# Kernel tuning notes

Measured on AMD Instinct MI355X. Metric: run time of the kernel, lower is better.

## Reference

```python
"""One inference step (DEPTH layers) of a Hymba-style hybrid decoder with adaLN conditioning.

Each layer: x += gate(c) * W_out[ NSA(h) * silu(z_a) ++ ShortConv(h) * silu(z_c) ],
h = RMSNorm(x) * (1 + scale(c)) + shift(c), where ONE combined input projection W_in
produces every head group's inputs (NSA q, three K/V pairs and branch gates; conv h, B, C;
the two SiLU gate paths). A final RMSNorm follows the stack.
NSA = compressed-block + gathered top-k selected-block + sliding-window attention (GQA),
combined by sigmoid gates, with a shared T5 relative-position bias (32 buckets per head).
ShortConv = B * causal_depthwise_conv3(C * h).

Inputs: x_prompt (BATCH, SEQ, D_MODEL), x_sample (DEC_BATCH, DEC_SEQ, D_MODEL),
  cache_{k,v}_{cmp,slc} (DEPTH, N_POOL, PAGE_SIZE, N_KV, HEAD_DIM)   paged, past K/V
  cache_{k,v}_win (DEPTH, DEC_BATCH, min(WINDOW, PAST_LEN), N_KV, HEAD_DIM)  window buffer
  state_conv (DEPTH, DEC_BATCH, CONV_W-1, D_CONV)   last conv-input rows
  page_table (DEC_BATCH, PAST_LEN // PAGE_SIZE) int32, c_prompt (BATCH, D_MODEL),
  c_sample (DEC_BATCH, D_MODEL), then weights.
Output tuple:
  y_prompt (BATCH, SEQ, D_MODEL), y_sample (DEC_BATCH, DEC_SEQ, D_MODEL),
  prompt: k_cmp, v_cmp, k_slc, v_slc (DEPTH, BATCH, SEQ, N_KV, HEAD_DIM),
          k_win, v_win (DEPTH, BATCH, min(WINDOW, SEQ), N_KV, HEAD_DIM),
          conv (DEPTH, BATCH, CONV_W-1, D_CONV),
  sample: k_cmp, v_cmp, k_slc, v_slc (DEPTH, DEC_BATCH, DEC_SEQ, N_KV, HEAD_DIM) new rows,
          k_win, v_win (DEPTH, DEC_BATCH, min(WINDOW, PAST_LEN), N_KV, HEAD_DIM) updated buffers,
          conv (DEPTH, DEC_BATCH, CONV_W-1, D_CONV) updated buffer.
"""
import math
import jax, jax.numpy as jnp
from jax import lax
import numpy as np

D_MODEL = 1024
BATCH = 4
SEQ = 8192
DEPTH = 1
DEC_BATCH = 32
DEC_SEQ = 4
PAST_LEN = 16384
PAGE_SIZE = 128

EXPAND = 2
D_MIX = EXPAND * D_MODEL
D_ATTN = D_MIX // 2
D_CONV = D_MIX - D_ATTN
HEAD_DIM = 64
N_HEADS = D_ATTN // HEAD_DIM
N_KV = 2
HPG = N_HEADS // N_KV
D_KV = N_KV * HEAD_DIM
BLK = 64
N_SEL = 16
WINDOW = 512
CMP_HID = 2 * HEAD_DIM
CONV_W = 3
N_BUCKETS = 32
MAX_DIST = 128
Q_BLOCK = 128
EPS = 1e-6
NEG = -1e30
PROJ_SIZES = (D_ATTN, D_KV, D_KV, D_KV, D_KV, D_KV, D_KV, 3 * N_HEADS, D_CONV, D_CONV, D_CONV, D_MIX)
D_IN = sum(PROJ_SIZES)


def rmsnorm(x, g):
    xf = x.astype(jnp.float32)
    y = xf * lax.rsqrt(jnp.mean(xf * xf, axis=-1, keepdims=True) + EPS)
    return (y * g.astype(jnp.float32)).astype(x.dtype)


def t5_bucket(dist):
    n = jnp.maximum(dist, 0)
    max_exact = N_BUCKETS // 2
    nf = jnp.maximum(n, max_exact).astype(jnp.float32)
    large = max_exact + (jnp.log(nf / max_exact) / math.log(MAX_DIST / max_exact)
                         * (N_BUCKETS - max_exact)).astype(jnp.int32)
    return jnp.where(n < max_exact, n, jnp.minimum(large, N_BUCKETS - 1))


def masked_softmax(logits, mask):
    p = jax.nn.softmax(jnp.where(mask, logits.astype(jnp.float32), NEG), axis=-1)
    return p * jnp.any(mask, axis=-1, keepdims=True)


def split_proj(u):
    offs = np.cumsum((0,) + PROJ_SIZES)
    return [u[..., int(offs[i]):int(offs[i + 1])] for i in range(len(PROJ_SIZES))]


def modulate_project(x, c, ada_w, ada_b, norm_g, w_in):
    shift, scale, gate = jnp.split(c @ ada_w + ada_b, 3, axis=-1)
    h = rmsnorm(x, norm_g) * (1 + scale[:, None, :]) + shift[:, None, :]
    return split_proj(h @ w_in), gate


def kv_heads(t):
    return t.reshape(t.shape[0], t.shape[1], N_KV, HEAD_DIM)


def compress(kv, pe, w1, w2):
    b, l, g, d = kv.shape
    blocks = kv.reshape(b, l // BLK, BLK, g, d) + pe[None, None, :, None, :]
    flat = blocks.transpose(0, 1, 3, 2, 4).reshape(b, l // BLK, g, BLK * d)
    return jax.nn.silu(flat @ w1) @ w2


def to_blocks(k):
    b, l, g, d = k.shape
    return k.reshape(b, l // BLK, BLK, g, d).transpose(0, 3, 1, 2, 4)


def nsa_attend(q, gts, q_pos, k_cmp, v_cmp, k_sel, v_sel, k_win, v_win, win_pos, rel_bias):
    qs = q * (HEAD_DIM ** -0.5)
    nb = k_cmp.shape[1]
    blk_start = jnp.arange(nb, dtype=jnp.int32) * BLK
    blk_end = blk_start + BLK - 1
    tab = rel_bias.reshape(N_BUCKETS, N_KV, HPG)
    d_cmp = q_pos[:, None] - blk_end[None, :]
    m_cmp = d_cmp >= 0
    lg = jnp.einsum('bqghd,bngd->bghqn', qs, k_cmp) + tab[t5_bucket(d_cmp)].transpose(2, 3, 0, 1)
    p_cmp = masked_softmax(lg, m_cmp)
    o_cmp = jnp.einsum('bghqn,bngd->bqghd', p_cmp.astype(v_cmp.dtype), v_cmp)
    imp = p_cmp.sum(axis=2)
    score = jnp.where(m_cmp, imp, jnp.where(blk_start[None, :] <= q_pos[:, None], 2.0, -1.0))
    top_s, idx = lax.top_k(score, min(N_SEL, nb))
    gather = jax.vmap(jax.vmap(lambda kb, ix: kb[ix]))
    ks = gather(k_sel, idx)
    vs = gather(v_sel, idx)
    s_pos = idx[..., None] * BLK + jnp.arange(BLK, dtype=jnp.int32)
    d_sel = q_pos[None, None, :, None, None] - s_pos
    m_sel = (d_sel >= 0) & (top_s[..., None] >= 0)
    b_sel = jax.vmap(lambda tb, bk: tb[bk], in_axes=(1, 1), out_axes=1)(tab, t5_bucket(d_sel))
    lg = jnp.einsum('bqghd,bgqnkd->bghqnk', qs, ks) + b_sel.transpose(0, 1, 5, 2, 3, 4)
    shp = lg.shape
    p_sel = masked_softmax(lg.reshape(shp[:4] + (-1,)), m_sel.reshape(m_sel.shape[:3] + (-1,))[:, :, None])
    o_sel = jnp.einsum('bghqnk,bgqnkd->bqghd', p_sel.reshape(shp).astype(vs.dtype), vs)
    d_win = q_pos[:, None] - win_pos[None, :]
    m_win = (d_win >= 0) & (d_win <= WINDOW) & (win_pos[None, :] >= 0)
    lg = jnp.einsum('bqghd,bwgd->bghqw', qs, k_win) + tab[t5_bucket(d_win)].transpose(2, 3, 0, 1)
    p_win = masked_softmax(lg, m_win)
    o_win = jnp.einsum('bghqw,bwgd->bqghd', p_win.astype(v_win.dtype), v_win)
    g = jax.nn.sigmoid(gts.astype(jnp.float32)).astype(q.dtype)[..., None]
    return g[:, :, 0] * o_cmp + g[:, :, 1] * o_sel + g[:, :, 2] * o_win


def nsa_prompt(q, gts, kc, vc, ksl, vsl, kw, vw, cmpw, rel_bias):
    b, s = q.shape[:2]
    k_cmp, v_cmp = compress(kc, *cmpw[:3]), compress(vc, *cmpw[3:])
    k_sel, v_sel = to_blocks(ksl), to_blocks(vsl)
    pad = ((0, 0), (WINDOW, 0), (0, 0), (0, 0))
    kw_pad, vw_pad = jnp.pad(kw, pad), jnp.pad(vw, pad)

    def q_block(i):
        s0 = i * Q_BLOCK
        qb = lax.dynamic_slice_in_dim(q, s0, Q_BLOCK, axis=1)
        gb = lax.dynamic_slice_in_dim(gts, s0, Q_BLOCK, axis=1)
        kwb = lax.dynamic_slice_in_dim(kw_pad, s0, WINDOW + Q_BLOCK, axis=1)
        vwb = lax.dynamic_slice_in_dim(vw_pad, s0, WINDOW + Q_BLOCK, axis=1)
        q_pos = s0 + jnp.arange(Q_BLOCK, dtype=jnp.int32)
        w_pos = s0 - WINDOW + jnp.arange(WINDOW + Q_BLOCK, dtype=jnp.int32)
        return nsa_attend(qb, gb, q_pos, k_cmp, v_cmp, k_sel, v_sel, kwb, vwb, w_pos, rel_bias)

    o = lax.map(q_block, jnp.arange(s // Q_BLOCK, dtype=jnp.int32))
    return jnp.moveaxis(o, 0, 1).reshape(b, s, D_ATTN)


def nsa_sample(q, gts, kc, vc, ksl, vsl, kw, vw, past_kc, past_vc, past_ks, past_vs,
               buf_kw, buf_vw, cmpw, rel_bias):
    b, t = q.shape[:2]
    past = past_kc.shape[1]
    pad_len = (-(past + t)) % BLK

    def full(p, n):
        return jnp.pad(jnp.concatenate([p, n], axis=1), ((0, 0), (0, pad_len), (0, 0), (0, 0)))

    k_cmp, v_cmp = compress(full(past_kc, kc), *cmpw[:3]), compress(full(past_vc, vc), *cmpw[3:])
    k_sel, v_sel = to_blocks(full(past_ks, ksl)), to_blocks(full(past_vs, vsl))
    k_win = jnp.concatenate([buf_kw, kw], axis=1)
    v_win = jnp.concatenate([buf_vw, vw], axis=1)
    q_pos = past + jnp.arange(t, dtype=jnp.int32)
    w_pos = past - buf_kw.shape[1] + jnp.arange(buf_kw.shape[1] + t, dtype=jnp.int32)
    o = nsa_attend(q, gts, q_pos, k_cmp, v_cmp, k_sel, v_sel, k_win, v_win, w_pos, rel_bias)
    return o.reshape(b, t, D_ATTN)


def short_conv(u_pad, w):
    t = u_pad.shape[1] - (CONV_W - 1)
    return sum(w[k] * u_pad[:, k:k + t] for k in range(CONV_W))


def merge_output(x, gate, o_attn, y_conv, z, w_out):
    z_a, z_c = z[..., :D_ATTN], z[..., D_ATTN:]
    o = jnp.concatenate([o_attn * jax.nn.silu(z_a), y_conv * jax.nn.silu(z_c)], axis=-1) @ w_out
    return x + gate[:, None, :] * o


def gather_pages(cache, page_table):
    g = cache[page_table]
    return g.reshape(g.shape[0], g.shape[1] * g.shape[2], g.shape[3], g.shape[4])


def setup_inputs(seed: int = 0) -> dict:
    key = jax.random.key(seed)
    ks = jax.random.split(key, 32)
    n_pages = PAST_LEN // PAGE_SIZE
    n_used = DEC_BATCH * n_pages
    n_pool = n_used + n_used // 4
    win_buf = min(WINDOW, PAST_LEN)

    def nrm(k, shape, s=1.0):
        return s * jax.random.normal(k, shape, jnp.float32)

    page_table = jax.random.permutation(ks[0], n_pool)[:n_used].reshape(DEC_BATCH, n_pages).astype(jnp.int32)
    kv_page = (DEPTH, n_pool, PAGE_SIZE, N_KV, HEAD_DIM)
    kv_win = (DEPTH, DEC_BATCH, win_buf, N_KV, HEAD_DIM)
    return {
        "x_prompt": nrm(ks[1], (BATCH, SEQ, D_MODEL)),
        "x_sample": nrm(ks[2], (DEC_BATCH, DEC_SEQ, D_MODEL)),
        "cache_k_cmp": nrm(ks[3], kv_page),
        "cache_v_cmp": nrm(ks[4], kv_page),
        "cache_k_slc": nrm(ks[5], kv_page),
        "cache_v_slc": nrm(ks[6], kv_page),
        "cache_k_win": nrm(ks[7], kv_win),
        "cache_v_win": nrm(ks[8], kv_win),
        "state_conv": nrm(ks[9], (DEPTH, DEC_BATCH, CONV_W - 1, D_CONV)),
        "page_table": page_table,
        "c_prompt": nrm(ks[10], (BATCH, D_MODEL)),
        "c_sample": nrm(ks[11], (DEC_BATCH, D_MODEL)),
        "ada_w": nrm(ks[12], (DEPTH, D_MODEL, 3 * D_MODEL), 0.5 * D_MODEL ** -0.5),
        "ada_b": nrm(ks[13], (DEPTH, 3 * D_MODEL), 0.02),
        "norm_g": 1.0 + nrm(ks[14], (DEPTH, D_MODEL), 0.02),
        "w_in": nrm(ks[15], (DEPTH, D_MODEL, D_IN), D_MODEL ** -0.5),
        "cmp_pe_k": nrm(ks[16], (DEPTH, BLK, HEAD_DIM), 0.1),
        "cmp_w1_k": nrm(ks[17], (DEPTH, BLK * HEAD_DIM, CMP_HID), (BLK * HEAD_DIM) ** -0.5),
        "cmp_w2_k": nrm(ks[18], (DEPTH, CMP_HID, HEAD_DIM), CMP_HID ** -0.5),
        "cmp_pe_v": nrm(ks[19], (DEPTH, BLK, HEAD_DIM), 0.1),
        "cmp_w1_v": nrm(ks[20], (DEPTH, BLK * HEAD_DIM, CMP_HID), (BLK * HEAD_DIM) ** -0.5),
        "cmp_w2_v": nrm(ks[21], (DEPTH, CMP_HID, HEAD_DIM), CMP_HID ** -0.5),
        "conv_w": nrm(ks[22], (DEPTH, CONV_W, D_CONV), 0.5),
        "w_out": nrm(ks[23], (DEPTH, D_MIX, D_MODEL), D_MIX ** -0.5),
        "rel_bias": nrm(ks[24], (N_BUCKETS, N_HEADS), 0.5),
        "final_g": 1.0 + nrm(ks[25], (D_MODEL,), 0.02),
    }


def reference(x_prompt, x_sample, cache_k_cmp, cache_v_cmp, cache_k_slc, cache_v_slc,
              cache_k_win, cache_v_win, state_conv, page_table, c_prompt, c_sample,
              ada_w, ada_b, norm_g, w_in, cmp_pe_k, cmp_w1_k, cmp_w2_k, cmp_pe_v, cmp_w1_v,
              cmp_w2_v, conv_w, w_out, rel_bias, final_g):
    xp, xs = x_prompt, x_sample
    prompt_states, sample_states = [], []
    for l in range(DEPTH):
        cmpw = (cmp_pe_k[l], cmp_w1_k[l], cmp_w2_k[l], cmp_pe_v[l], cmp_w1_v[l], cmp_w2_v[l])
        (q, kc, vc, ksl, vsl, kw, vw, gts, hc, bc, cc, z), gate = modulate_project(
            xp, c_prompt, ada_w[l], ada_b[l], norm_g[l], w_in[l])
        b, s = q.shape[:2]
        q = q.reshape(b, s, N_KV, HPG, HEAD_DIM)
        gts = gts.reshape(b, s, 3, N_KV, HPG)
        kc, vc, ksl, vsl, kw, vw = (kv_heads(t) for t in (kc, vc, ksl, vsl, kw, vw))
        o_attn = nsa_prompt(q, gts, kc, vc, ksl, vsl, kw, vw, cmpw, rel_bias)
        u = cc * hc
        y_conv = bc * short_conv(jnp.pad(u, ((0, 0), (CONV_W - 1, 0), (0, 0))), conv_w[l])
        xp = merge_output(xp, gate, o_attn, y_conv, z, w_out[l])
        w_keep = min(WINDOW, s)
        prompt_states.append((kc, vc, ksl, vsl, kw[:, -w_keep:], vw[:, -w_keep:], u[:, -(CONV_W - 1):]))
        (q, kc, vc, ksl, vsl, kw, vw, gts, hc, bc, cc, z), gate = modulate_project(
            xs, c_sample, ada_w[l], ada_b[l], norm_g[l], w_in[l])
        b, t = q.shape[:2]
        q = q.reshape(b, t, N_KV, HPG, HEAD_DIM)
        gts = gts.reshape(b, t, 3, N_KV, HPG)
        kc, vc, ksl, vsl, kw, vw = (kv_heads(a) for a in (kc, vc, ksl, vsl, kw, vw))
        buf_kw, buf_vw = cache_k_win[l], cache_v_win[l]
        o_attn = nsa_sample(q, gts, kc, vc, ksl, vsl, kw, vw,
                            gather_pages(cache_k_cmp[l], page_table), gather_pages(cache_v_cmp[l], page_table),
                            gather_pages(cache_k_slc[l], page_table), gather_pages(cache_v_slc[l], page_table),
                            buf_kw, buf_vw, cmpw, rel_bias)
        u = cc * hc
        u_pad = jnp.concatenate([state_conv[l].astype(u.dtype), u], axis=1)
        y_conv = bc * short_conv(u_pad, conv_w[l])
        xs = merge_output(xs, gate, o_attn, y_conv, z, w_out[l])
        nbuf = buf_kw.shape[1]
        new_kw = jnp.concatenate([buf_kw, kw], axis=1)[:, -nbuf:]
        new_vw = jnp.concatenate([buf_vw, vw], axis=1)[:, -nbuf:]
        sample_states.append((kc, vc, ksl, vsl, new_kw, new_vw, u_pad[:, -(CONV_W - 1):]))
    y_prompt = rmsnorm(xp, final_g)
    y_sample = rmsnorm(xs, final_g)
    p_kc, p_vc, p_ks, p_vs, p_kw, p_vw, p_cv = (jnp.stack(a) for a in zip(*prompt_states))
    s_kc, s_vc, s_ks, s_vs, s_kw, s_vw, s_cv = (jnp.stack(a) for a in zip(*sample_states))
    return (y_prompt, y_sample, p_kc, p_vc, p_ks, p_vs, p_kw, p_vw, p_cv,
            s_kc, s_vc, s_ks, s_vs, s_kw, s_vw, s_cv)
```

## Files before the change

### kernel.hip

```cpp
#include <hip/hip_runtime.h>
#include <cstdio>
#include <cstdint>

#define LAS __attribute__((address_space(3)))
#define GAS __attribute__((address_space(1)))
typedef unsigned short bf16_t;
typedef short bf16x8 __attribute__((ext_vector_type(8)));
typedef float f32x4 __attribute__((ext_vector_type(4)));
typedef unsigned u32x4 __attribute__((ext_vector_type(4)));
typedef unsigned u32x2 __attribute__((ext_vector_type(2)));

constexpr int DM = 1024, SEQ = 8192, NB = 4, DB = 32, DS = 4, PAST = 16384;
constexpr int NPR = NB * SEQ;
constexpr int NSR = DB * DS;
constexpr int MROWS = 33024;
constexpr int DIN = 6960, NIN_PAD = 7168, DMIX = 2048;
constexpr int C_Q = 0, C_KV = 1024, C_G = 1792, C_HC = 1840, C_BC = 2864, C_CC = 3888, C_ZA = 4912, C_ZC = 5936;
constexpr float LOG2E = 1.4426950408889634f;
constexpr float QSCALE = 0.125f * LOG2E;
constexpr float EPS = 1e-6f;
constexpr float NEG_INF = -__builtin_inff();

constexpr size_t O_YP = 0;
constexpr size_t O_YS = O_YP + (size_t)NPR * DM;
constexpr size_t O_PKC = O_YS + (size_t)NSR * DM;
constexpr size_t SZ_PKV = (size_t)NPR * 128;
constexpr size_t O_PKW = O_PKC + 4 * SZ_PKV;
constexpr size_t SZ_PW = (size_t)NB * 512 * 128;
constexpr size_t O_PCV = O_PKW + 2 * SZ_PW;
constexpr size_t O_SKC = O_PCV + (size_t)NB * 2 * 1024;
constexpr size_t SZ_SKV = (size_t)NSR * 128;
constexpr size_t O_SKW = O_SKC + 4 * SZ_SKV;
constexpr size_t SZ_SW = (size_t)DB * 512 * 128;
constexpr size_t O_SCV = O_SKW + 2 * SZ_SW;
constexpr size_t O_END = O_SCV + (size_t)DB * 2 * 1024;
static_assert(O_END == 55320576, "output size");

constexpr size_t MiB = 1u << 20;
constexpr size_t WS_CTL = 0, CTL_ZERO_BYTES = 1 * MiB;
constexpr size_t WS_MOD = 1 * MiB;
constexpr size_t WS_BT = 1 * MiB + 512 * 1024;
constexpr size_t WS_B1 = WS_BT + 16384;
constexpr size_t WS_WINT = 2 * MiB;
constexpr size_t WS_WOUTT = 18 * MiB;
constexpr size_t WS_W1T = 22 * MiB;
constexpr size_t WS_KCMPP = 24 * MiB;
constexpr size_t WS_VCMPT = 24 * MiB + 512 * 1024;
constexpr size_t WS_KCMPS = 25 * MiB;
constexpr size_t WS_VCMPS = 29 * MiB;
constexpr size_t WS_G = 33 * MiB;
constexpr size_t WS_RSQ = 40 * MiB;
constexpr size_t WS_H = 48 * MiB;
constexpr size_t WS_Q = 114 * MiB;
constexpr size_t WS_SZA = 179 * MiB;
constexpr size_t WS_U = 244 * MiB;
constexpr size_t WS_BCZ = 309 * MiB;
constexpr size_t WS_OWIN = 374 * MiB;
constexpr size_t WS_A2 = 439 * MiB;
constexpr size_t WS_KC = 568 * MiB;
constexpr size_t WS_VC = 576 * MiB, WS_KSL = 584 * MiB, WS_KW = 592 * MiB, WS_VSLT = 600 * MiB, WS_VWT = 608 * MiB;
constexpr size_t WS_END = 616 * MiB;

constexpr int LDS_CTL = 153600;
constexpr int LDS_BYTES = 153600 + 1024;

__device__ __forceinline__ unsigned pk_bf16(float lo, float hi) { unsigned r; asm("v_cvt_pk_bf16_f32 %0, %1, %2" : "=v"(r) : "v"(lo), "v"(hi)); return r; }
__device__ __forceinline__ float bf2f(unsigned short b) { return __uint_as_float(((unsigned)b) << 16); }
__device__ __forceinline__ float bflo(unsigned w) { return __uint_as_float(w << 16); }
__device__ __forceinline__ float bfhi(unsigned w) { return __uint_as_float(w & 0xffff0000u); }
__device__ __forceinline__ float fexp2(float x) { return __builtin_amdgcn_exp2f(x); }
__device__ __forceinline__ float frcp(float x) { return __builtin_amdgcn_rcpf(x); }
__device__ __forceinline__ float sigmoidf_(float x) { return frcp(1.f + fexp2(-LOG2E * x)); }
__device__ __forceinline__ float siluf_(float x) { return x * sigmoidf_(x); }
__device__ __forceinline__ float wave_sum(float v) {
#pragma unroll
    for (int o = 1; o < 64; o <<= 1) v += __shfl_xor(v, o);
    return v;
}
__device__ __forceinline__ float wave_max(float v) {
#pragma unroll
    for (int o = 1; o < 64; o <<= 1) v = fmaxf(v, __shfl_xor(v, o));
    return v;
}
#define LDS_WAIT() asm volatile("s_waitcnt lgkmcnt(0)" ::: "memory")
#define VM_WAIT() asm volatile("s_waitcnt vmcnt(0)" ::: "memory")

#define XB_TMO      128
#define XB_XCNT(j)  (256  + 64 * (j))
#define XB_XSUB(j)  (1280 + 64 * (j))
#define XB_XGEN(j)  (2304 + 64 * (j))
#define XB_TOP      3328
#define XB_TOPGEN   3392
#define XCD_BAR_WORDS 3456
#define XB_SPIN_CAP (1u << 18)
__device__ __forceinline__ unsigned xb_ld(unsigned* p)              { return __hip_atomic_load(p, __ATOMIC_RELAXED, __HIP_MEMORY_SCOPE_AGENT); }
__device__ __forceinline__ unsigned xb_add(unsigned* p, unsigned v) { return __hip_atomic_fetch_add(p, v, __ATOMIC_RELAXED, __HIP_MEMORY_SCOPE_AGENT); }
__device__ __forceinline__ unsigned xb_xcc_id() { return (unsigned)__builtin_amdgcn_s_getreg((3 << 11) | 20) & 0xFu; }
#define XB_SPIN(cond, bar) do { unsigned _sp = 0; while (cond) { __builtin_amdgcn_s_sleep(1); \
    if ((++_sp & 255u) == 0u) { if (xb_ld(&(bar)[XB_TMO])) break; if (_sp > XB_SPIN_CAP) { atomicAdd(&(bar)[XB_TMO], 1u); break; } } } } while (0)
struct XcdBarrier { unsigned* bar; unsigned x; volatile LAS unsigned* st; };
__device__ __forceinline__ XcdBarrier xcd_barrier_post(unsigned* bar, volatile LAS unsigned* st) {
    XcdBarrier b; b.bar = bar; b.x = xb_xcc_id(); b.st = st;
    if (threadIdx.x == 0) (void)xb_add(&bar[XB_XCNT(b.x)], 1u);
    return b;
}
__device__ __forceinline__ void xcd_barrier_complete(unsigned* bar, unsigned x, unsigned& nloc, unsigned& nx) {
    const unsigned G = gridDim.x * gridDim.y * gridDim.z;
    unsigned sum, cnt, mine, sp = 0u;
    for (;;) {
        sum = 0u; cnt = 0u; mine = 0u;
#pragma unroll
        for (unsigned j = 0; j < 16; ++j) { const unsigned c = xb_ld(&bar[XB_XCNT(j)]); sum += c; cnt += (c > 0u) ? 1u : 0u; mine = (j == x) ? c : mine; }
        if (sum == G) break;
        __builtin_amdgcn_s_sleep(1);
        if ((++sp & 255u) == 0u) { if (xb_ld(&bar[XB_TMO])) break; if (sp > XB_SPIN_CAP) { atomicAdd(&bar[XB_TMO], 1u); break; } }
    }
    nloc = mine > 0u ? mine : 1u; nx = cnt > 0u ? cnt : 1u;
}
__device__ __forceinline__ void xcd_barrier(const XcdBarrier& b) {
    asm volatile("s_waitcnt vmcnt(0)" ::: "memory");
    __syncthreads();
    if (threadIdx.x == 0) {
        unsigned* bar = b.bar;
        __builtin_amdgcn_s_waitcnt(0);
        unsigned nloc = b.st[0], nx = b.st[1];
        if (nloc == 0u) { xcd_barrier_complete(bar, b.x, nloc, nx); b.st[0] = nloc; b.st[1] = nx; }
        const unsigned old = xb_add(&bar[XB_XSUB(b.x)], 1u);
        const unsigned gen = old / nloc;
        if (old + 1u == (gen + 1u) * nloc) {
            __builtin_amdgcn_fence(__ATOMIC_RELEASE, "agent");
            asm volatile("s_waitcnt vmcnt(0)" ::: "memory");
            const unsigned og = xb_add(&bar[XB_TOP], 1u);
            const unsigned tg = og / nx;
            if (og + 1u == (tg + 1u) * nx) xb_add(&bar[XB_TOPGEN], 1u);
            else XB_SPIN(xb_ld(&bar[XB_TOPGEN]) == tg, bar);
            __builtin_amdgcn_fence(__ATOMIC_ACQUIRE, "agent");
            xb_add(&bar[XB_XGEN(b.x)], 1u);
            asm volatile("s_waitcnt vmcnt(0)" ::: "memory");
        } else {
            XB_SPIN(xb_ld(&bar[XB_XGEN(b.x)]) == gen, bar);
            __builtin_amdgcn_fence(__ATOMIC_ACQUIRE, "agent");
            asm volatile("s_waitcnt vmcnt(0)" ::: "memory");
        }
    }
    __syncthreads();
}

namespace pg8 {
constexpr int BM = 256, BK = 64, HALF = 128, HTB = HALF * BK * 2, STAGE_BYTES = 8 * HTB, NXCD = 8, WGM = 8;
__host__ __device__ __forceinline__ int lds_byte(int r, int c) { const int st = (r >> 4) * 2 + (c >> 5), rr = r & 15, cc = c & 31, ob = rr * 64 + cc * 2; return st * 1024 + (ob ^ (((ob >> 9) & 1) << 5)); }
__host__ __device__ __forceinline__ void stage_rc(int b, int& R, int& C) { const int st = b / 1024, sb = b % 1024, swz = sb ^ (((sb >> 9) & 1) << 5); R = (st >> 1) * 16 + swz / 64; C = (st & 1) * 32 + (swz % 64) / 2; }
struct Unit { int pm, pn; };
struct Gemm { const bf16_t* A; const bf16_t* Bt; int M, N, K; };
struct StaticOrder {
    int nM, nN, nwg, G, c;
    __host__ __device__ void init(int M, int N, int G_, int c_) { nM = M / BM; nN = N / BM; nwg = nM * nN; G = G_; c = c_; }
    __host__ __device__ bool next(int i, Unit& u) const {
        const long L = (long)i * G + c; if (L >= nwg) return false;
        int wgid = (int)L; { const int q = nwg / NXCD, r = nwg % NXCD, xcd = wgid % NXCD, off = wgid / NXCD; wgid = (xcd < r ? xcd * (q + 1) : r * (q + 1) + (xcd - r) * q) + off; }
        const int nig = WGM * nN, gid = wgid / nig, fm = gid * WGM, gsz = (nM - fm) < WGM ? (nM - fm) : WGM;
        u.pm = fm + ((wgid % nig) % gsz); u.pn = (wgid % nig) / gsz; return true;
    }
    __device__ __forceinline__ void a_ready(const Unit&) const {}
    __device__ __forceinline__ void done(const Unit&) const {}
};
template <class Epi, class Sched, bool ALIGN_EPI = false, bool SP2 = false>
__device__ __forceinline__ void gemm_phase(LAS unsigned char* lds, const Gemm g, const Sched& S, const Epi& E) {
    const int tid = threadIdx.x, wid = __builtin_amdgcn_readfirstlane(tid >> 6), lane = tid & 63, wr = wid >> 2, wc = wid & 3, fr = lane & 15, fq = lane >> 4;
    const int K = g.K, nt = K / BK;
    unsigned voffA[2], voffB[2];
#pragma unroll
    for (int i = 0; i < 2; ++i) { int R, C; stage_rc(tid * 16 + i * 8192, R, C); voffA[i] = (unsigned)(R * K + C) * 2u; voffB[i] = (unsigned)(R * K + C) * 2u; }
    const size_t kstep = (size_t)(BK * 2);
    const size_t hstep = (size_t)HALF * K * 2;
    const size_t tstep = 2 * hstep;
    const unsigned ldsw = (unsigned)wid * 1024u;
    const int aoff = lds_byte(wr * 64 + fr, fq * 8), boff = lds_byte(wc * 32 + fr, fq * 8);
#define PG8_SA(b, h) (((b) * 2 + (h)) * HTB)
#define PG8_SB(b, h) ((4 + (b) * 2 + (h)) * HTB)
#define PG8_STAGE(bufoff, gbase, voff) do { _Pragma("unroll") for (int _i = 0; _i < 2; ++_i) \
        __builtin_amdgcn_global_load_lds((const unsigned*)((const char*)(gbase) + (voff)[_i]), (LAS unsigned*)(lds + (bufoff) + ldsw + _i * 8192), 16, 0, 0); } while (0)
#define PG8_LDA(dst, b, h) do { _Pragma("unroll") for (int m = 0; m < 4; ++m) _Pragma("unroll") for (int k = 0; k < 2; ++k) dst[m][k] = *(const LAS bf16x8*)(lds + PG8_SA(b, h) + aoff + m * 2048 + k * 1024); } while (0)
#define PG8_LDB(dst, b, h) do { _Pragma("unroll") for (int n = 0; n < 2; ++n) _Pragma("unroll") for (int k = 0; k < 2; ++k) dst[n][k] = *(const LAS bf16x8*)(lds + PG8_SB(b, h) + boff + n * 2048 + k * 1024); } while (0)
#define PG8_MMA(ai, bj, At, Bt) do { __builtin_amdgcn_s_setprio(1); _Pragma("unroll") for (int m = 0; m < 4; ++m) _Pragma("unroll") for (int n = 0; n < 2; ++n) _Pragma("unroll") for (int k = 0; k < 2; ++k) \
        acc[ai][bj][m][n] = __builtin_amdgcn_mfma_f32_16x16x32_bf16(Bt[n][k], At[m][k], acc[ai][bj][m][n], 0, 0, 0); __builtin_amdgcn_s_setprio(0); } while (0)
#define PG8_WAIT_V(n) asm volatile("s_waitcnt vmcnt(" #n ")" ::: "memory")
#define PG8_WAIT_L(n) asm volatile("s_waitcnt lgkmcnt(" #n ")" ::: "memory")
#define PG8_BAR __builtin_amdgcn_s_barrier()
#define PG8_SCHED __builtin_amdgcn_sched_barrier(0)
    Unit cur, nxt; int ui = 0;
    if (!S.next(0, cur)) return;
    f32x4 acc[2][2][4][2];
#pragma unroll
    for (int a = 0; a < 2; ++a)
#pragma unroll
        for (int b = 0; b < 2; ++b)
#pragma unroll
            for (int m = 0; m < 4; ++m)
#pragma unroll
                for (int n = 0; n < 2; ++n) acc[a][b][m][n] = (f32x4){0.f, 0.f, 0.f, 0.f};
    bf16x8 At[4][2], B0[2][2], B1[2][2];
    const char* cA = (const char*)g.A + (size_t)cur.pm * tstep; const char* cB = (const char*)g.Bt + (size_t)cur.pn * tstep;
    S.a_ready(cur);
    if constexpr (SP2) {
        PG8_STAGE(PG8_SB(0, 0), cB, voffB); PG8_STAGE(PG8_SB(0, 1), cB + hstep, voffB); PG8_STAGE(PG8_SA(0, 0), cA, voffA); PG8_STAGE(PG8_SA(0, 1), cA + hstep, voffA);
        if (wr == 1) PG8_BAR;
        PG8_WAIT_V(2); PG8_BAR;
        PG8_STAGE(PG8_SB(1, 0), cB + kstep, voffB); PG8_STAGE(PG8_SA(1, 0), cA + kstep, voffA); PG8_STAGE(PG8_SB(1, 1), cB + hstep + kstep, voffB);
        PG8_WAIT_V(6); PG8_BAR;
    } else {
        PG8_STAGE(PG8_SB(0, 0), cB, voffB); PG8_STAGE(PG8_SA(0, 0), cA, voffA); PG8_STAGE(PG8_SB(0, 1), cB + hstep, voffB); PG8_STAGE(PG8_SA(0, 1), cA + hstep, voffA);
        if (wr == 1) PG8_BAR;
        PG8_WAIT_V(4); PG8_BAR;
        PG8_STAGE(PG8_SB(1, 0), cB + kstep, voffB); PG8_STAGE(PG8_SA(1, 0), cA + kstep, voffA); PG8_STAGE(PG8_SB(1, 1), cB + hstep + kstep, voffB);
        PG8_WAIT_V(6); PG8_BAR;
    }
    for (;;) {
        const bool has_next = S.next(ui + 1, nxt);
        const char* nA = has_next ? (const char*)g.A + (size_t)nxt.pm * tstep : cA; const char* nB = has_next ? (const char*)g.Bt + (size_t)nxt.pn * tstep : cB;
        for (int t = 0; t < nt; t += 2) {
            const bool last = (t == nt - 2);
            const char* a1 = cA + (size_t)(t + 1) * kstep;
            const char* a2 = last ? nA : cA + (size_t)(t + 2) * kstep; const char* b2 = last ? nB : cB + (size_t)(t + 2) * kstep;
            const char* a3 = a2 + kstep; const char* b3 = b2 + kstep;
            if (last && has_next) S.a_ready(nxt);
            if constexpr (SP2) {
            PG8_LDB(B0, 0, 0); PG8_LDB(B1, 0, 1); PG8_SCHED; PG8_LDA(At, 0, 0); PG8_STAGE(PG8_SA(1, 1), a1 + hstep, voffA);
            PG8_WAIT_V(8); PG8_WAIT_L(0); PG8_BAR; PG8_MMA(0, 0, At, B0); PG8_MMA(0, 1, At, B1); PG8_BAR; PG8_SCHED;
            PG8_LDA(At, 0, 1); PG8_STAGE(PG8_SB(0, 0), b2, voffB); PG8_STAGE(PG8_SB(0, 1), b2 + hstep, voffB); PG8_STAGE(PG8_SA(0, 0), a2, voffA);
            PG8_WAIT_V(8); PG8_WAIT_L(0); PG8_BAR; PG8_MMA(1, 0, At, B0); PG8_MMA(1, 1, At, B1); PG8_BAR; PG8_SCHED;
            PG8_LDB(B0, 1, 0); PG8_LDB(B1, 1, 1); PG8_SCHED; PG8_LDA(At, 1, 0); PG8_STAGE(PG8_SA(0, 1), a2 + hstep, voffA);
            PG8_WAIT_V(8); PG8_WAIT_L(0); PG8_BAR; PG8_MMA(0, 0, At, B0); PG8_MMA(0, 1, At, B1); PG8_BAR; PG8_SCHED;
            PG8_LDA(At, 1, 1); PG8_STAGE(PG8_SB(1, 0), b3, voffB); PG8_STAGE(PG8_SB(1, 1), b3 + hstep, voffB); PG8_STAGE(PG8_SA(1, 0), a3, voffA);
            PG8_WAIT_V(8); PG8_WAIT_L(0); PG8_BAR; PG8_MMA(1, 0, At, B0); PG8_MMA(1, 1, At, B1); PG8_BAR; PG8_SCHED;
            } else {
            PG8_LDB(B0, 0, 0); PG8_SCHED; PG8_LDA(At, 0, 0); PG8_STAGE(PG8_SA(1, 1), a1 + hstep, voffA);
            PG8_WAIT_L(8); PG8_BAR; PG8_WAIT_L(0); PG8_MMA(0, 0, At, B0); PG8_BAR; PG8_SCHED;
            PG8_LDB(B1, 0, 1); PG8_STAGE(PG8_SB(0, 0), b2, voffB);
            PG8_BAR; PG8_WAIT_L(0); PG8_MMA(0, 1, At, B1); PG8_BAR;
            PG8_LDA(At, 0, 1); PG8_STAGE(PG8_SA(0, 0), a2, voffA);
            PG8_BAR; PG8_WAIT_L(0); PG8_MMA(1, 0, At, B0); PG8_BAR; PG8_SCHED;
            PG8_STAGE(PG8_SB(0, 1), b2 + hstep, voffB);
            PG8_WAIT_V(6); PG8_BAR; PG8_MMA(1, 1, At, B1); PG8_BAR;
            PG8_LDB(B0, 1, 0); PG8_SCHED; PG8_LDA(At, 1, 0); PG8_STAGE(PG8_SA(0, 1), a2 + hstep, voffA);
            PG8_WAIT_L(8); PG8_BAR; PG8_WAIT_L(0); PG8_MMA(0, 0, At, B0); PG8_BAR; PG8_SCHED;
            PG8_LDB(B1, 1, 1); PG8_STAGE(PG8_SB(1, 0), b3, voffB);
            PG8_BAR; PG8_WAIT_L(0); PG8_MMA(0, 1, At, B1); PG8_BAR;
            PG8_LDA(At, 1, 1); PG8_STAGE(PG8_SA(1, 0), a3, voffA);
            PG8_BAR; PG8_WAIT_L(0); PG8_MMA(1, 0, At, B0); PG8_BAR; PG8_SCHED;
            PG8_STAGE(PG8_SB(1, 1), b3 + hstep, voffB);
            PG8_WAIT_V(6); PG8_BAR; PG8_MMA(1, 1, At, B1); PG8_BAR;
            }
        }
        if constexpr (ALIGN_EPI) { if (wr == 0) PG8_BAR; }
        E(acc, cur, wr, wc, fr, fq); S.done(cur);
        if (!has_next) break;
#pragma unroll
        for (int a = 0; a < 2; ++a)
#pragma unroll
            for (int b = 0; b < 2; ++b)
#pragma unroll
                for (int m = 0; m < 4; ++m)
#pragma unroll
                    for (int n = 0; n < 2; ++n) acc[a][b][m][n] = (f32x4){0.f, 0.f, 0.f, 0.f};
        cur = nxt; cA = nA; cB = nB; ++ui;
        if constexpr (ALIGN_EPI) { if (wr == 1) PG8_BAR; }
    }
    PG8_WAIT_V(0);
    if constexpr (!ALIGN_EPI) { if (wr == 0) PG8_BAR; }
    PG8_BAR;
#undef PG8_SA
#undef PG8_SB
#undef PG8_STAGE
#undef PG8_LDA
#undef PG8_LDB
#undef PG8_MMA
#undef PG8_WAIT_V
#undef PG8_WAIT_L
#undef PG8_BAR
#undef PG8_SCHED
}
}

struct Args {
    const float* x_prompt; const float* x_sample;
    const float* cache_k_cmp; const float* cache_v_cmp; const float* cache_k_slc; const float* cache_v_slc;
    const float* cache_k_win; const float* cache_v_win; const float* state_conv; const int* page_table;
    const float* c_prompt; const float* c_sample; const float* ada_w; const float* ada_b; const float* norm_g; const float* w_in;
    const float* cmp_pe_k; const float* cmp_w1_k; const float* cmp_w2_k; const float* cmp_pe_v; const float* cmp_w1_v; const float* cmp_w2_v;
    const float* conv_w; const float* w_out; const float* rel_bias; const float* final_g;
    float* out; unsigned char* ws; int ph_lo, ph_hi;
};
struct Frame {
    LAS unsigned char* lds; int tid, lane, wave, G, bid;
};

__host__ __device__ __forceinline__ int vslot32(int kk) { return kk < 16 ? 8 * (kk >> 2) + (kk & 3) : 8 * ((kk - 16) >> 2) + 4 + (kk & 3); }
__host__ __device__ __forceinline__ int inv_perm32(int lo) { return 16 * ((lo >> 2) & 1) + 4 * (lo >> 3) + (lo & 3); }

__device__ __forceinline__ void transpose_item(const float* W, int ldw, int src0, int nvalid, bf16_t* WT, int K, int dst0, bool perm, int k0, LAS float* scr, int lane) {
    const int c = lane & 31;
#pragma unroll 8
    for (int i = 0; i < 32; ++i) { const int kk = 2 * i + (lane >> 5); scr[kk * 33 + c] = (c < nvalid) ? W[(size_t)(k0 + kk) * ldw + src0 + c] : 0.f; }
    LDS_WAIT(); asm volatile("" ::: "memory");
    const int c8 = lane & 7;
#pragma unroll
    for (int j = 0; j < 4; ++j) { const int n = (lane >> 3) + 8 * j; const LAS float* s = scr + (8 * c8) * 33 + n;
        u32x4 o; o.x = pk_bf16(s[0 * 33], s[1 * 33]); o.y = pk_bf16(s[2 * 33], s[3 * 33]); o.z = pk_bf16(s[4 * 33], s[5 * 33]); o.w = pk_bf16(s[6 * 33], s[7 * 33]);
        const int dn = perm ? inv_perm32(n) : n;
        *(u32x4*)(WT + (size_t)(dst0 + dn) * K + k0 + 8 * c8) = o; }
    LDS_WAIT(); asm volatile("" ::: "memory");
}
__device__ __forceinline__ void win_group_src(int pg, int& src0, int& nvalid) {
    const int pn = pg >> 3, bj = (pg >> 2) & 1, wc = pg & 3; nvalid = 32;
    if (pn < 4) src0 = C_Q + 256 * pn + 128 * bj + 32 * wc;
    else if (pn < 8) src0 = C_ZA + 256 * (pn - 4) + 128 * bj + 32 * wc;
    else if (pn < 11) src0 = C_KV + 128 * (2 * (pn - 8) + bj) + 32 * wc;
    else if (pn == 11) { src0 = C_G + 32 * wc; nvalid = bj ? 0 : (wc == 0 ? 32 : (wc == 1 ? 16 : 0)); if (nvalid == 0) src0 = 0; }
    else if (pn < 20) src0 = (bj ? C_CC : C_HC) + 128 * (pn - 12) + 32 * wc;
    else src0 = (bj ? C_ZC : C_BC) + 128 * (pn - 20) + 32 * wc;
}

__device__ __forceinline__ void p0a(const Args& a, Frame& F) {
    unsigned char* ws = a.ws;
    {
        LAS float* scr = (LAS float*)(F.lds + F.wave * 8704);
        const int gw = F.bid * 8 + F.wave, NGW = F.G * 8;
        constexpr int I_IN = 224 * 16, I_OUT = 32 * 32, I_W1 = 4 * 64;
        constexpr int NITEMS = I_IN + I_OUT + 2 * I_W1;
        for (int it = gw; it < NITEMS; it += NGW) {
            int r = it;
            if (r < I_IN) { const int pg = r >> 4, kb = r & 15; int src0, nv; win_group_src(pg, src0, nv);
                transpose_item(a.w_in, DIN, src0, nv, (bf16_t*)(ws + WS_WINT), DM, pg * 32, true, kb * 64, scr, F.lane); continue; }
            r -= I_IN;
            if (r < I_OUT) { const int pg = r >> 5, kb = r & 31;
                transpose_item(a.w_out, DM, pg * 32, 32, (bf16_t*)(ws + WS_WOUTT), DMIX, pg * 32, true, kb * 64, scr, F.lane); continue; }
            r -= I_OUT;
            const int kv = r >= I_W1; if (kv) r -= I_W1;
            { const int pg = r >> 6, kb = r & 63;
              transpose_item(kv ? a.cmp_w1_v : a.cmp_w1_k, 128, pg * 32, 32, (bf16_t*)(ws + WS_W1T) + (size_t)kv * 128 * 4096, 4096, pg * 32, false, kb * 64, scr, F.lane); }
        }
    }
    __syncthreads();
    {
        LAS float* CS = (LAS float*)(F.lds) + F.wave * (18 * 128);
        LAS float* RED = (LAS float*)(F.lds + 73728);
        float* MOD = (float*)(ws + WS_MOD);
        for (int job = F.bid; job < 96; job += F.G) {
            const int cg = job >> 1, rh = job & 1, n = cg * 64 + F.lane, kb = F.wave * 128;
            for (int i = F.lane; i < 18 * 128; i += 64) { const int r = rh * 18 + i / 128, k = kb + (i & 127);
                CS[i] = (r < 4) ? a.c_prompt[r * DM + k] : a.c_sample[(r - 4) * DM + k]; }
            LDS_WAIT(); asm volatile("" ::: "memory");
            float acc[18];
#pragma unroll
            for (int r = 0; r < 18; ++r) acc[r] = 0.f;
            for (int k16 = 0; k16 < 128; k16 += 16) {
                float wv[16];
#pragma unroll
                for (int i = 0; i < 16; ++i) wv[i] = a.ada_w[(size_t)(kb + k16 + i) * 3072 + n];
#pragma unroll
                for (int q = 0; q < 4; ++q)
#pragma unroll
                    for (int r = 0; r < 18; ++r) { const f32x4 c4 = *(const LAS f32x4*)(CS + r * 128 + k16 + 4 * q); acc[r] += c4.x * wv[4 * q] + c4.y * wv[4 * q + 1] + c4.z * wv[4 * q + 2] + c4.w * wv[4 * q + 3]; }
            }
#pragma unroll
            for (int r = 0; r < 18; ++r) RED[(F.wave * 18 + r) * 64 + F.lane] = acc[r];
            __syncthreads();
            for (int o = F.tid; o < 18 * 64; o += 512) { const int r = o >> 6, l = o & 63; float s = 0.f;
#pragma unroll
                for (int w = 0; w < 8; ++w) s += RED[(w * 18 + r) * 64 + l];
                MOD[(rh * 18 + r) * 3072 + cg * 64 + l] = s + a.ada_b[cg * 64 + l]; }
            __syncthreads();
        }
    }
    if (F.bid == F.G - 3) {
        float* BT = (float*)(ws + WS_BT);
        for (int i = F.tid; i < 129 * 16; i += 512) { const int d = i >> 4, hh = i & 15; int bk;
            if (d < 16) bk = d; else { int lg = 16 + (int)(log((double)d / 16.0) / log(8.0) * 16.0); bk = lg < 31 ? lg : 31; }
            BT[i] = a.rel_bias[bk * 16 + hh] * LOG2E; }
    }
    {
        const size_t per = (size_t)508 * 128 / 4;
        const size_t total = 2 * DB * per;
        for (size_t i = (size_t)F.bid * 512 + F.tid; i < total; i += (size_t)F.G * 512) {
            const int t = (int)(i / (DB * per)); const size_t r = i % (DB * per); const int sb = (int)(r / per); const size_t o = r % per;
            const f32x4* src = (const f32x4*)((t ? a.cache_v_win : a.cache_k_win) + ((size_t)sb * 512 + 4) * 128) + o;
            f32x4* dst = (f32x4*)(a.out + O_SKW + (size_t)t * SZ_SW + (size_t)sb * 512 * 128) + o;
            *dst = *src;
        }
    }
}

__device__ __forceinline__ void p0b_rows(const Args& a, Frame& F) {
    const float* MOD = (const float*)(a.ws + WS_MOD); bf16_t* H = (bf16_t*)(a.ws + WS_H);
    const int gw = F.bid * 8 + F.wave, NGW = F.G * 8;
    for (int row = gw; row < MROWS; row += NGW) {
        unsigned long long* o8 = (unsigned long long*)(H + (size_t)row * DM) + F.lane;
        if (row >= NPR + NSR) {
#pragma unroll
            for (int j = 0; j < 4; ++j) o8[64 * j] = 0ull;
            continue; }
        const float* xr; int mr;
        if (row < NPR) { xr = a.x_prompt + (size_t)row * DM; mr = row >> 13; } else { xr = a.x_sample + (size_t)(row - NPR) * DM; mr = 4 + ((row - NPR) >> 2); }
        const f32x4* x4 = (const f32x4*)xr + F.lane;
        f32x4 v[4]; float s = 0.f;
#pragma unroll
        for (int j = 0; j < 4; ++j) { v[j] = x4[64 * j]; s += (v[j].x * v[j].x + v[j].y * v[j].y) + (v[j].z * v[j].z + v[j].w * v[j].w); }
        const float rstd = 1.f / sqrtf(wave_sum(s) * (1.f / DM) + EPS);
        const float* shift = MOD + (size_t)mr * 3072; const float* scale = shift + 1024;
#pragma unroll
        for (int j = 0; j < 4; ++j) { const int c = 4 * F.lane + 256 * j;
            const f32x4 g = *(const f32x4*)(a.norm_g + c), sc = *(const f32x4*)(scale + c), sh = *(const f32x4*)(shift + c);
            const f32x4 y = (v[j] * rstd * g) * (sc + 1.f) + sh;
            o8[64 * j] = (unsigned long long)pk_bf16(y.x, y.y) | ((unsigned long long)pk_bf16(y.z, y.w) << 32); }
    }
}

struct EpiIn {
    float* out; unsigned char* ws;
    __device__ __forceinline__ void operator()(const f32x4 (&acc)[2][2][4][2], const pg8::Unit& u, int wr, int wc, int fr, int fq) const {
        const int pn = u.pn, lc0 = wc * 32 + fq * 8;
#pragma unroll
        for (int ai = 0; ai < 2; ++ai)
#pragma unroll
            for (int m = 0; m < 4; ++m) {
                const int row = u.pm * 256 + ai * 128 + wr * 64 + m * 16 + fr;
                if (row >= NPR + NSR) continue;
                const f32x4 a0 = acc[ai][0][m][0], a1 = acc[ai][0][m][1], b0 = acc[ai][1][m][0], b1 = acc[ai][1][m][1];
                if (pn < 4) {
                    bf16_t* d = (bf16_t*)(ws + WS_Q) + (size_t)row * DM + 256 * pn + lc0;
                    u32x4 w0, w1;
                    w0.x = pk_bf16(a0.x * QSCALE, a0.y * QSCALE); w0.y = pk_bf16(a0.z * QSCALE, a0.w * QSCALE); w0.z = pk_bf16(a1.x * QSCALE, a1.y * QSCALE); w0.w = pk_bf16(a1.z * QSCALE, a1.w * QSCALE);
                    w1.x = pk_bf16(b0.x * QSCALE, b0.y * QSCALE); w1.y = pk_bf16(b0.z * QSCALE, b0.w * QSCALE); w1.z = pk_bf16(b1.x * QSCALE, b1.y * QSCALE); w1.w = pk_bf16(b1.z * QSCALE, b1.w * QSCALE);
                    *(u32x4*)d = w0; *(u32x4*)(d + 128) = w1;
                } else if (pn < 8) {
                    bf16_t* d = (bf16_t*)(ws + WS_SZA) + (size_t)row * DM + 256 * (pn - 4) + lc0;
                    u32x4 w0, w1;
                    w0.x = pk_bf16(siluf_(a0.x), siluf_(a0.y)); w0.y = pk_bf16(siluf_(a0.z), siluf_(a0.w)); w0.z = pk_bf16(siluf_(a1.x), siluf_(a1.y)); w0.w = pk_bf16(siluf_(a1.z), siluf_(a1.w));
                    w1.x = pk_bf16(siluf_(b0.x), siluf_(b0.y)); w1.y = pk_bf16(siluf_(b0.z), siluf_(b0.w)); w1.z = pk_bf16(siluf_(b1.x), siluf_(b1.y)); w1.w = pk_bf16(siluf_(b1.z), siluf_(b1.w));
                    *(u32x4*)d = w0; *(u32x4*)(d + 128) = w1;
                } else if (pn < 11) {
#pragma unroll
                    for (int bj = 0; bj < 2; ++bj) {
                        const int ti = 2 * (pn - 8) + bj; const f32x4 v0 = bj ? b0 : a0, v1 = bj ? b1 : a1;
                        float* fo = nullptr;
                        if (row < NPR) {
                            const int s = row & (SEQ - 1), b = row >> 13;
                            if (ti < 4) fo = out + O_PKC + (size_t)ti * SZ_PKV + (size_t)row * 128 + lc0;
                            else if (s >= SEQ - 512) fo = out + O_PKW + (size_t)(ti - 4) * SZ_PW + ((size_t)b * 512 + (s - (SEQ - 512))) * 128 + lc0;
                            if (ti == 0 || ti == 1 || ti == 2 || ti == 4) {
                                const size_t base = ti == 0 ? WS_KC : ti == 1 ? WS_VC : ti == 2 ? WS_KSL : WS_KW;
                                u32x4 w; w.x = pk_bf16(v0.x, v0.y); w.y = pk_bf16(v0.z, v0.w); w.z = pk_bf16(v1.x, v1.y); w.w = pk_bf16(v1.z, v1.w);
                                *(u32x4*)((bf16_t*)(ws + base) + (size_t)row * 128 + lc0) = w;
                            } else {
                                bf16_t* vt = (bf16_t*)(ws + (ti == 3 ? WS_VSLT : WS_VWT));
                                const int g = lc0 >> 6, d0 = lc0 & 63, blk = s >> 6, kk = s & 63, slot = (kk & 32) + vslot32(kk & 31);
                                bf16_t* p = vt + (((size_t)(b * 2 + g) * 128 + blk) * 64 + d0) * 64 + slot;
                                const unsigned w0 = pk_bf16(v0.x, v0.y), w1 = pk_bf16(v0.z, v0.w), w2 = pk_bf16(v1.x, v1.y), w3 = pk_bf16(v1.z, v1.w);
                                p[0] = (bf16_t)w0; p[64] = (bf16_t)(w0 >> 16); p[128] = (bf16_t)w1; p[192] = (bf16_t)(w1 >> 16);
                                p[256] = (bf16_t)w2; p[320] = (bf16_t)(w2 >> 16); p[384] = (bf16_t)w3; p[448] = (bf16_t)(w3 >> 16);
                            }
                        } else {
                            const int sr = row - NPR, sb = sr >> 2, t = sr & 3;
                            if (ti < 4) fo = out + O_SKC + (size_t)ti * SZ_SKV + (size_t)sr * 128 + lc0;
                            else fo = out + O_SKW + (size_t)(ti - 4) * SZ_SW + ((size_t)sb * 512 + 508 + t) * 128 + lc0;
                        }
                        if (fo) { *(f32x4*)fo = v0; *(f32x4*)(fo + 4) = v1; }
                    }
                } else if (pn == 11) {
                    if (lc0 < 48) { float* d = (float*)(ws + WS_G) + (size_t)row * 48 + lc0;
                        *(f32x4*)d = (f32x4){sigmoidf_(a0.x), sigmoidf_(a0.y), sigmoidf_(a0.z), sigmoidf_(a0.w)};
                        *(f32x4*)(d + 4) = (f32x4){sigmoidf_(a1.x), sigmoidf_(a1.y), sigmoidf_(a1.z), sigmoidf_(a1.w)}; }
                } else if (pn < 20) {
                    const int ch = 128 * (pn - 12) + lc0; const f32x4 u0 = a0 * b0, u1 = a1 * b1;
                    u32x4 w; w.x = pk_bf16(u0.x, u0.y); w.y = pk_bf16(u0.z, u0.w); w.z = pk_bf16(u1.x, u1.y); w.w = pk_bf16(u1.z, u1.w);
                    *(u32x4*)((bf16_t*)(ws + WS_U) + (size_t)row * DM + ch) = w;
                    float* fo = nullptr;
                    if (row < NPR) { const int s = row & (SEQ - 1); if (s >= SEQ - 2) fo = out + O_PCV + ((size_t)(row >> 13) * 2 + (s - (SEQ - 2))) * 1024 + ch; }
                    else { const int sr = row - NPR, t = sr & 3; if (t >= 2) fo = out + O_SCV + ((size_t)(sr >> 2) * 2 + (t - 2)) * 1024 + ch; }
                    if (fo) { *(f32x4*)fo = u0; *(f32x4*)(fo + 4) = u1; }
                } else {
                    const int ch = 128 * (pn - 20) + lc0;
                    u32x4 w; w.x = pk_bf16(a0.x * siluf_(b0.x), a0.y * siluf_(b0.y)); w.y = pk_bf16(a0.z * siluf_(b0.z), a0.w * siluf_(b0.w));
                    w.z = pk_bf16(a1.x * siluf_(b1.x), a1.y * siluf_(b1.y)); w.w = pk_bf16(a1.z * siluf_(b1.z), a1.w * siluf_(b1.w));
                    *(u32x4*)((bf16_t*)(ws + WS_BCZ) + (size_t)row * DM + ch) = w;
                }
            }
    }
};

struct EpiOut {
    float* out; unsigned char* ws; const float* x_prompt; const float* x_sample;
    __device__ __forceinline__ void operator()(const f32x4 (&acc)[2][2][4][2], const pg8::Unit& u, int wr, int wc, int fr, int fq) const {
        const int pn = u.pn, lc0 = wc * 32 + fq * 8; const float* MOD = (const float*)(ws + WS_MOD); float* RSQ = (float*)(ws + WS_RSQ);
#pragma unroll
        for (int ai = 0; ai < 2; ++ai)
#pragma unroll
            for (int m = 0; m < 4; ++m) {
                const int row = u.pm * 256 + ai * 128 + wr * 64 + m * 16 + fr;
                const bool valid = row < NPR + NSR; float ss = 0.f;
                if (valid) {
                    const float* xr; float* yr; int mr;
                    if (row < NPR) { xr = x_prompt + (size_t)row * DM; yr = out + O_YP + (size_t)row * DM; mr = row >> 13; }
                    else { xr = x_sample + (size_t)(row - NPR) * DM; yr = out + O_YS + (size_t)(row - NPR) * DM; mr = 4 + ((row - NPR) >> 2); }
                    const float* gate = MOD + (size_t)mr * 3072 + 2048;
#pragma unroll
                    for (int bj = 0; bj < 2; ++bj)
#pragma unroll
                        for (int n = 0; n < 2; ++n) { const int c = 256 * pn + 128 * bj + lc0 + 4 * n;
                            const f32x4 o = *(const f32x4*)(xr + c) + *(const f32x4*)(gate + c) * acc[ai][bj][m][n];
                            ss += (o.x * o.x + o.y * o.y) + (o.z * o.z + o.w * o.w);
                            *(f32x4*)(yr + c) = o; }
                }
                ss += __shfl_xor(ss, 16); ss += __shfl_xor(ss, 32);
                if (valid && fq == 0) RSQ[(size_t)row * 16 + pn * 4 + wc] = ss;
            }
    }
};

__device__ __forceinline__ void p5_rows(const Args& a, Frame& F) {
    const float* RSQ = (const float*)(a.ws + WS_RSQ);
    const int gw = F.bid * 8 + F.wave, NGW = F.G * 8;
    for (int row = gw; row < NPR + NSR; row += NGW) {
        float s = (F.lane < 16) ? RSQ[(size_t)row * 16 + F.lane] : 0.f;
        s = wave_sum(s);
        const float rstd = 1.f / sqrtf(s * (1.f / DM) + EPS);
        f32x4* y4 = (f32x4*)(row < NPR ? a.out + O_YP + (size_t)row * DM : a.out + O_YS + (size_t)(row - NPR) * DM) + F.lane;
#pragma unroll
        for (int j = 0; j < 4; ++j) { const f32x4 g = *((const f32x4*)a.final_g + F.lane + 64 * j); y4[64 * j] = y4[64 * j] * rstd * g; }
    }
}

__device__ __forceinline__ void conv_rows(const Args& a, Frame& F) {
    const bf16_t* U = (const bf16_t*)(a.ws + WS_U); const bf16_t* BCZ = (const bf16_t*)(a.ws + WS_BCZ); bf16_t* A2 = (bf16_t*)(a.ws + WS_A2);
    const size_t total = (size_t)(NPR + NSR) * 128;
    for (size_t i = (size_t)F.bid * 512 + F.tid; i < total; i += (size_t)F.G * 512) {
        const int row = (int)(i >> 7), c = (int)(i & 127) * 8;
        float um2[8], um1[8], u0[8], bz[8];
        { const u32x4 w = *(const u32x4*)(U + (size_t)row * DM + c); u0[0] = bflo(w.x); u0[1] = bfhi(w.x); u0[2] = bflo(w.y); u0[3] = bfhi(w.y); u0[4] = bflo(w.z); u0[5] = bfhi(w.z); u0[6] = bflo(w.w); u0[7] = bfhi(w.w); }
        { const u32x4 w = *(const u32x4*)(BCZ + (size_t)row * DM + c); bz[0] = bflo(w.x); bz[1] = bfhi(w.x); bz[2] = bflo(w.y); bz[3] = bfhi(w.y); bz[4] = bflo(w.z); bz[5] = bfhi(w.z); bz[6] = bflo(w.w); bz[7] = bfhi(w.w); }
        int t; const float* st = nullptr;
        if (row < NPR) t = row & (SEQ - 1); else { t = (row - NPR) & 3; st = a.state_conv + (size_t)((row - NPR) >> 2) * 2 * 1024 + c; }
        if (t >= 1) { const u32x4 w = *(const u32x4*)(U + (size_t)(row - 1) * DM + c); um1[0] = bflo(w.x); um1[1] = bfhi(w.x); um1[2] = bflo(w.y); um1[3] = bfhi(w.y); um1[4] = bflo(w.z); um1[5] = bfhi(w.z); um1[6] = bflo(w.w); um1[7] = bfhi(w.w); }
        else if (st) {
#pragma unroll
            for (int j = 0; j < 8; ++j) um1[j] = st[1024 + j]; }
        else {
#pragma unroll
            for (int j = 0; j < 8; ++j) um1[j] = 0.f; }
        if (t >= 2) { const u32x4 w = *(const u32x4*)(U + (size_t)(row - 2) * DM + c); um2[0] = bflo(w.x); um2[1] = bfhi(w.x); um2[2] = bflo(w.y); um2[3] = bfhi(w.y); um2[4] = bflo(w.z); um2[5] = bfhi(w.z); um2[6] = bflo(w.w); um2[7] = bfhi(w.w); }
        else if (st) {
#pragma unroll
            for (int j = 0; j < 8; ++j) um2[j] = st[(t == 1 ? 1024 : 0) + j]; }
        else {
#pragma unroll
            for (int j = 0; j < 8; ++j) um2[j] = 0.f; }
        float r[8];
#pragma unroll
        for (int j = 0; j < 8; ++j) r[j] = (a.conv_w[c + j] * um2[j] + a.conv_w[1024 + c + j] * um1[j] + a.conv_w[2048 + c + j] * u0[j]) * bz[j];
        u32x4 o; o.x = pk_bf16(r[0], r[1]); o.y = pk_bf16(r[2], r[3]); o.z = pk_bf16(r[4], r[5]); o.w = pk_bf16(r[6], r[7]);
        *(u32x4*)(A2 + (size_t)row * DMIX + 1024 + c) = o;
    }
}
__device__ __forceinline__ void a2_zero_pad(const Args& a, Frame& F) {
    bf16_t* A2 = (bf16_t*)(a.ws + WS_A2) + (size_t)(NPR + NSR) * DMIX;
    const size_t total = (size_t)(MROWS - NPR - NSR) * DMIX / 8;
    for (size_t i = (size_t)F.bid * 512 + F.tid; i < total; i += (size_t)F.G * 512) *(u32x4*)(A2 + i * 8) = (u32x4){0u, 0u, 0u, 0u};
}

template <int MODE> __device__ __forceinline__ void compress_unit(const Args& a, Frame& F, int kv, int tl) {
    LAS unsigned char* L = F.lds;
    constexpr int PITCH = 72, STG = 128 * PITCH * 2;
    const int tid = F.tid, lane = F.lane, w = F.wave, r16 = lane & 15, kq = lane >> 4;
    const int R = tid >> 2, c4 = tid & 3;
    const float* srcf = nullptr; const bf16_t* srcb = nullptr;
    if (MODE == 0) { const int sb = tl >> 2, blk = (tl & 3) * 64 + (R >> 1), g = R & 1; const int page = a.page_table[sb * 128 + (blk >> 1)];
        srcf = (kv ? a.cache_v_cmp : a.cache_k_cmp) + (((size_t)page * 128 + (blk & 1) * 64) * 2 + g) * 64 + c4 * 16; }
    else { const int GR = tl * 128 + R, bblk = GR >> 1, g = GR & 1, b = bblk >> 7, blk = bblk & 127;
        srcb = (const bf16_t*)(a.ws + (kv ? WS_VC : WS_KC)) + ((size_t)(b * SEQ + blk * 64)) * 128 + g * 64 + c4 * 16; }
    const bf16_t* wsrc = (const bf16_t*)(a.ws + WS_W1T) + (size_t)kv * 128 * 4096 + (size_t)R * 4096 + c4 * 16;
    const int wm = w >> 1, wn = w & 1;
    f32x4 acc[2][4];
#pragma unroll
    for (int i = 0; i < 2; ++i)
#pragma unroll
        for (int j = 0; j < 4; ++j) acc[i][j] = (f32x4){0.f, 0.f, 0.f, 0.f};
    u32x4 ra[2], rb[2];
    const float* pe = (kv ? a.cmp_pe_v : a.cmp_pe_k) + c4 * 16;
    auto load = [&](int ks) {
        const f32x4* pp = (const f32x4*)(pe + ks * 64); const f32x4 e0 = pp[0], e1 = pp[1], e2 = pp[2], e3 = pp[3];
        f32x4 v0, v1, v2, v3;
        if (MODE == 0) { const f32x4* p = (const f32x4*)(srcf + (size_t)ks * 128); v0 = p[0]; v1 = p[1]; v2 = p[2]; v3 = p[3]; }
        else { const u32x4* p = (const u32x4*)(srcb + (size_t)ks * 128); const u32x4 w0 = p[0], w1 = p[1];
            v0 = (f32x4){bflo(w0.x), bfhi(w0.x), bflo(w0.y), bfhi(w0.y)}; v1 = (f32x4){bflo(w0.z), bfhi(w0.z), bflo(w0.w), bfhi(w0.w)};
            v2 = (f32x4){bflo(w1.x), bfhi(w1.x), bflo(w1.y), bfhi(w1.y)}; v3 = (f32x4){bflo(w1.z), bfhi(w1.z), bflo(w1.w), bfhi(w1.w)}; }
        v0 = v0 + e0; v1 = v1 + e1; v2 = v2 + e2; v3 = v3 + e3;
        ra[0] = (u32x4){pk_bf16(v0.x, v0.y), pk_bf16(v0.z, v0.w), pk_bf16(v1.x, v1.y), pk_bf16(v1.z, v1.w)};
        ra[1] = (u32x4){pk_bf16(v2.x, v2.y), pk_bf16(v2.z, v2.w), pk_bf16(v3.x, v3.y), pk_bf16(v3.z, v3.w)};
        const u32x4* q = (const u32x4*)(wsrc + ks * 64); rb[0] = q[0]; rb[1] = q[1];
    };
    auto store = [&](int st) {
        LAS unsigned char* pa = L + st * STG + (R * PITCH + c4 * 16) * 2; LAS unsigned char* pb = L + 2 * STG + st * STG + (R * PITCH + c4 * 16) * 2;
        *(LAS u32x4*)pa = ra[0]; *(LAS u32x4*)(pa + 16) = ra[1]; *(LAS u32x4*)pb = rb[0]; *(LAS u32x4*)(pb + 16) = rb[1];
    };
    load(0); store(0); __syncthreads();
    for (int ks = 0; ks < 64; ++ks) {
        const int st = ks & 1;
        if (ks + 1 < 64) load(ks + 1);
        LAS const unsigned char* As = L + st * STG; LAS const unsigned char* Bs = L + 2 * STG + st * STG;
#pragma unroll
        for (int s = 0; s < 2; ++s) {
            bf16x8 af[2], bfr[4];
#pragma unroll
            for (int mi = 0; mi < 2; ++mi) af[mi] = *(const LAS bf16x8*)(As + ((32 * wm + 16 * mi + r16) * PITCH + 32 * s + 8 * kq) * 2);
#pragma unroll
            for (int ni = 0; ni < 4; ++ni) bfr[ni] = *(const LAS bf16x8*)(Bs + ((64 * wn + 16 * ni + r16) * PITCH + 32 * s + 8 * kq) * 2);
#pragma unroll
            for (int mi = 0; mi < 2; ++mi)
#pragma unroll
                for (int ni = 0; ni < 4; ++ni) acc[mi][ni] = __builtin_amdgcn_mfma_f32_16x16x32_bf16(af[mi], bfr[ni], acc[mi][ni], 0, 0, 0);
        }
        if (ks + 1 < 64) store(st ^ 1);
        __syncthreads();
    }
    LAS float* HID = (LAS float*)L; LAS float* W2s = (LAS float*)(L + 67584);
#pragma unroll
    for (int mi = 0; mi < 2; ++mi)
#pragma unroll
        for (int ni = 0; ni < 4; ++ni) { const int col = 64 * wn + 16 * ni + r16;
#pragma unroll
            for (int r = 0; r < 4; ++r) HID[(32 * wm + 16 * mi + 4 * kq + r) * 132 + col] = siluf_(acc[mi][ni][r]); }
    { const f32x4* w2 = (const f32x4*)(kv ? a.cmp_w2_v : a.cmp_w2_k);
#pragma unroll
      for (int i = 0; i < 4; ++i) ((LAS f32x4*)W2s)[tid + 512 * i] = w2[tid + 512 * i]; }
    __syncthreads();
    {
        float o[16];
#pragma unroll
        for (int j = 0; j < 16; ++j) o[j] = 0.f;
        for (int n = 0; n < 128; ++n) { const float h = HID[R * 132 + n]; const LAS f32x4* wr = (const LAS f32x4*)(W2s + n * 64 + c4 * 16);
#pragma unroll
            for (int q = 0; q < 4; ++q) { const f32x4 wv = wr[q]; o[4 * q] += h * wv.x; o[4 * q + 1] += h * wv.y; o[4 * q + 2] += h * wv.z; o[4 * q + 3] += h * wv.w; } }
        if (MODE == 0) { const int sb = tl >> 2, blk = (tl & 3) * 64 + (R >> 1), g = R & 1;
            float* d = (float*)(a.ws + (kv ? WS_VCMPS : WS_KCMPS)) + ((size_t)(sb * 2 + g) * 256 + blk) * 64 + c4 * 16;
#pragma unroll
            for (int q = 0; q < 4; ++q) *(f32x4*)(d + 4 * q) = (f32x4){o[4 * q], o[4 * q + 1], o[4 * q + 2], o[4 * q + 3]}; }
        else { const int GR = tl * 128 + R, bblk = GR >> 1, g = GR & 1, b = bblk >> 7, blk = bblk & 127;
            if (kv == 0) { bf16_t* d = (bf16_t*)(a.ws + WS_KCMPP) + ((size_t)(b * 2 + g) * 128 + blk) * 64 + c4 * 16;
                *(u32x4*)d = (u32x4){pk_bf16(o[0], o[1]), pk_bf16(o[2], o[3]), pk_bf16(o[4], o[5]), pk_bf16(o[6], o[7])};
                *(u32x4*)(d + 8) = (u32x4){pk_bf16(o[8], o[9]), pk_bf16(o[10], o[11]), pk_bf16(o[12], o[13]), pk_bf16(o[14], o[15])}; }
            else { bf16_t* d = (bf16_t*)(a.ws + WS_VCMPT) + ((size_t)(b * 2 + g) * 64 + c4 * 16) * 128 + (blk & ~31) + vslot32(blk & 31);
#pragma unroll
                for (int j = 0; j < 16; ++j) d[(size_t)j * 128] = (bf16_t)(pk_bf16(o[j], 0.f) & 0xffffu); } }
    }
    __syncthreads();
}

__device__ __forceinline__ int swz_off(int row, int chunk) { return row * 128 + ((chunk ^ (row & 7)) << 4); }
constexpr int NST = 4, STB = 16384;
__device__ __forceinline__ void tile_dma(const bf16_t* Kbg, const bf16_t* Vtbg, int j, LAS unsigned char* stage, int w, int lane) {
    const int c = w * 64 + lane, row = c >> 3, sc = (c & 7) ^ (row & 7);
    __builtin_amdgcn_global_load_lds((const unsigned*)(Kbg + (size_t)(64 * j + row) * 128 + sc * 8), (LAS unsigned*)(stage + w * 1024), 16, 0, 0);
    __builtin_amdgcn_global_load_lds((const unsigned*)(Vtbg + (size_t)j * 4096 + row * 64 + sc * 8), (LAS unsigned*)(stage + 8192 + w * 1024), 16, 0, 0);
}
__device__ __forceinline__ void tile_wait(int ahead) {
    if (ahead >= 2) asm volatile("s_waitcnt vmcnt(4)" ::: "memory"); else if (ahead == 1) asm volatile("s_waitcnt vmcnt(2)" ::: "memory"); else asm volatile("s_waitcnt vmcnt(0)" ::: "memory");
}
__device__ __forceinline__ void build_xt(const Args& a, Frame& F, int off, int DMAX, int NE, int DLIM, int g) {
    const float* BT = (const float*)(a.ws + WS_BT); LAS float* d = (LAS float*)(F.lds + off);
    for (int i = F.tid; i < NE * 8; i += 512) { const int dd = DMAX - (i >> 3); d[i] = (dd < 0 || dd > DLIM) ? NEG_INF : BT[(dd > 128 ? 128 : dd) * 16 + g * 8 + (i & 7)]; }
}
template <int DMAX, bool COLSEL>
__device__ __forceinline__ void pair_tile(f32x4 (&O)[4], float& mrun, float& lrun, const bf16x8 (&Qf)[2], LAS const unsigned char* Kt, LAS const unsigned char* Vt,
                                          LAS const float* XT, int r16, int kq, bool colsel, int dbase, int hh) {
    f32x4 S[4];
#pragma unroll
    for (int m = 0; m < 4; ++m) { S[m] = (f32x4){0.f, 0.f, 0.f, 0.f};
#pragma unroll
        for (int s = 0; s < 2; ++s) { const bf16x8 kf = *(const LAS bf16x8*)(Kt + swz_off(16 * m + r16, 4 * s + kq)); S[m] = __builtin_amdgcn_mfma_f32_16x16x32_bf16(kf, Qf[s], S[m], 0, 0, 0); } }
    const int dbc = dbase < DMAX ? dbase : DMAX;
    LAS const float* bp = XT + (4 * kq - dbc + DMAX) * 8 + (hh & 7);
    const float cadd = (COLSEL && !colsel) ? NEG_INF : 0.f;
    float mx = NEG_INF;
#pragma unroll
    for (int m = 0; m < 4; ++m)
#pragma unroll
        for (int r = 0; r < 4; ++r) { float v = S[m][r] + bp[(16 * m + r) * 8]; if (COLSEL) v += cadd; S[m][r] = v; mx = fmaxf(mx, v); }
    mx = fmaxf(mx, __shfl_xor(mx, 16)); mx = fmaxf(mx, __shfl_xor(mx, 32));
    const float mnew = fmaxf(mrun, mx), msafe = (mnew == NEG_INF) ? 0.f : mnew;
    const float alpha = fexp2(mrun - msafe);
    float ps = 0.f;
#pragma unroll
    for (int m = 0; m < 4; ++m)
#pragma unroll
        for (int r = 0; r < 4; ++r) { const float p = fexp2(S[m][r] - msafe); S[m][r] = p; ps += p; }
    lrun = lrun * alpha + ps; mrun = mnew;
    if (__any(alpha != 1.f)) {
#pragma unroll
        for (int md = 0; md < 4; ++md) O[md] = O[md] * alpha; }
    bf16x8 Pf[2];
#pragma unroll
    for (int s = 0; s < 2; ++s) { const u32x4 w = (u32x4){pk_bf16(S[2 * s][0], S[2 * s][1]), pk_bf16(S[2 * s][2], S[2 * s][3]), pk_bf16(S[2 * s + 1][0], S[2 * s + 1][1]), pk_bf16(S[2 * s + 1][2], S[2 * s + 1][3])};
        Pf[s] = __builtin_bit_cast(bf16x8, w); }
#pragma unroll
    for (int md = 0; md < 4; ++md)
#pragma unroll
        for (int s = 0; s < 2; ++s) { const bf16x8 vf = *(const LAS bf16x8*)(Vt + swz_off(16 * md + r16, 4 * s + kq)); O[md] = __builtin_amdgcn_mfma_f32_16x16x32_bf16(vf, Pf[s], O[md], 0, 0, 0); }
}

template <int DMAX>
__device__ __forceinline__ void quad_tile(f32x4 (&O)[4][4], float (&mrun)[4], float (&lrun)[4], LAS const bf16x8* QL, LAS const unsigned char* Kt, LAS const unsigned char* Vt,
                                          LAS const float* XT, int r16, int kq, int dbase0, int hh) {
    bf16x8 Pf[4][2];
    {
        bf16x8 kf[4][2];
#pragma unroll
        for (int m = 0; m < 4; ++m)
#pragma unroll
            for (int s = 0; s < 2; ++s) kf[m][s] = *(const LAS bf16x8*)(Kt + swz_off(16 * m + r16, 4 * s + kq));
        LAS const float* bp3 = XT + (4 * kq - dbase0 - 6 + DMAX) * 8 + (hh & 7);
#pragma unroll
        for (int p = 0; p < 4; ++p) {
            f32x4 S[4]; float mx = NEG_INF; const bf16x8 q0 = QL[(p * 2) * 64], q1 = QL[(p * 2 + 1) * 64];
#pragma unroll
            for (int m = 0; m < 4; ++m) { S[m] = __builtin_amdgcn_mfma_f32_16x16x32_bf16(kf[m][0], q0, (f32x4){0.f, 0.f, 0.f, 0.f}, 0, 0, 0); S[m] = __builtin_amdgcn_mfma_f32_16x16x32_bf16(kf[m][1], q1, S[m], 0, 0, 0); }
#pragma unroll
            for (int m = 0; m < 4; ++m)
#pragma unroll
                for (int r = 0; r < 4; ++r) { const float v = S[m][r] + bp3[(16 * m + r + 6 - 2 * p) * 8]; S[m][r] = v; mx = fmaxf(mx, v); }
            mx = fmaxf(mx, __shfl_xor(mx, 16)); mx = fmaxf(mx, __shfl_xor(mx, 32));
            const float mnew = fmaxf(mrun[p], mx), msafe = (mnew == NEG_INF) ? 0.f : mnew;
            const float alpha = fexp2(mrun[p] - msafe);
            float ps = 0.f;
#pragma unroll
            for (int m = 0; m < 4; ++m)
#pragma unroll
                for (int r = 0; r < 4; ++r) { const float pr = fexp2(S[m][r] - msafe); S[m][r] = pr; ps += pr; }
            lrun[p] = lrun[p] * alpha + ps; mrun[p] = mnew;
            if (__any(alpha != 1.f)) {
#pragma unroll
                for (int md = 0; md < 4; ++md) O[p][md] = O[p][md] * alpha; }
#pragma unroll
            for (int s = 0; s < 2; ++s) { const u32x4 w = (u32x4){pk_bf16(S[2 * s][0], S[2 * s][1]), pk_bf16(S[2 * s][2], S[2 * s][3]), pk_bf16(S[2 * s + 1][0], S[2 * s + 1][1]), pk_bf16(S[2 * s + 1][2], S[2 * s + 1][3])};
                Pf[p][s] = __builtin_bit_cast(bf16x8, w); }
        }
    }
    __builtin_amdgcn_sched_barrier(0);
    {
        bf16x8 vf[4][2];
#pragma unroll
        for (int md = 0; md < 4; ++md)
#pragma unroll
            for (int s = 0; s < 2; ++s) vf[md][s] = *(const LAS bf16x8*)(Vt + swz_off(16 * md + r16, 4 * s + kq));
#pragma unroll
        for (int p = 0; p < 4; ++p)
#pragma unroll
            for (int md = 0; md < 4; ++md) { O[p][md] = __builtin_amdgcn_mfma_f32_16x16x32_bf16(vf[md][0], Pf[p][0], O[p][md], 0, 0, 0); O[p][md] = __builtin_amdgcn_mfma_f32_16x16x32_bf16(vf[md][1], Pf[p][1], O[p][md], 0, 0, 0); }
    }
    __builtin_amdgcn_sched_barrier(0);
}

constexpr int AT_RING = 0;
constexpr int AT_KCMP = 65536;
constexpr int AT_VCMP = 81920;
constexpr int AT_SCORE = 98304;
constexpr int AT_XT = 131072;
constexpr int WIN_XT = 65536;
constexpr int WIN_QL = 65536 + 20480;
constexpr int SEL_DMAX = 255, SEL_NE = 319, WIN_DMAX = 575, WIN_NE = 639;
static_assert(AT_XT + SEL_NE * 32 <= LDS_CTL && WIN_XT + WIN_NE * 32 <= WIN_QL && WIN_QL + 65536 <= LDS_CTL, "attention LDS map");

__device__ __forceinline__ void win_unit(const Args& a, Frame& F, int b, int g, int qb) {
    LAS unsigned char* L = F.lds; const int lane = F.lane, w = F.wave, r16 = lane & 15, kq = lane >> 4, slot = r16 >> 3, h = r16 & 7, hh = g * 8 + h;
    const bf16_t* Kbg = (const bf16_t*)(a.ws + WS_KW) + (size_t)b * SEQ * 128 + g * 64;
    const bf16_t* Vtbg = (const bf16_t*)(a.ws + WS_VWT) + (size_t)(b * 2 + g) * 128 * 4096;
    const bf16_t* Qb = (const bf16_t*)(a.ws + WS_Q);
    LAS const float* XT = (LAS const float*)(L + WIN_XT);
    const int j0 = qb >= 8 ? qb - 8 : 0;
#pragma unroll
    for (int t = 0; t < 3; ++t) if (j0 + t <= qb) tile_dma(Kbg, Vtbg, j0 + t, L + AT_RING + t * STB, w, lane);
    build_xt(a, F, WIN_XT, WIN_DMAX, WIN_NE, 512, g);
    LAS bf16x8* QL = (LAS bf16x8*)(L + WIN_QL + w * 8192) + lane;
#pragma unroll
    for (int p = 0; p < 4; ++p) { const int q = qb * 64 + w * 8 + 2 * p + slot; const bf16_t* qp = Qb + ((size_t)(b * SEQ + q)) * DM + g * 512 + h * 64 + 8 * kq;
        QL[(p * 2) * 64] = *(const bf16x8*)qp; QL[(p * 2 + 1) * 64] = *(const bf16x8*)(qp + 32); }
    f32x4 O[4][4]; float mr[4], lr[4];
#pragma unroll
    for (int p = 0; p < 4; ++p) { mr[p] = NEG_INF; lr[p] = 0.f;
#pragma unroll
        for (int md = 0; md < 4; ++md) O[p][md] = (f32x4){0.f, 0.f, 0.f, 0.f}; }
    asm volatile("s_waitcnt vmcnt(0) lgkmcnt(0)" ::: "memory");
    for (int j = j0; j <= qb; ++j) {
        tile_wait((qb - j) < 2 ? (qb - j) : 2);
        asm volatile("s_waitcnt lgkmcnt(0)" ::: "memory"); __builtin_amdgcn_s_barrier(); asm volatile("" ::: "memory");
        if (j + 3 <= qb) tile_dma(Kbg, Vtbg, j + 3, L + AT_RING + ((j - j0 + 3) % NST) * STB, w, lane);
        LAS const unsigned char* Kt = L + AT_RING + ((j - j0) % NST) * STB; LAS const unsigned char* Vt = Kt + 8192;
        quad_tile<WIN_DMAX>(O, mr, lr, QL, Kt, Vt, XT, r16, kq, 64 * (qb - j) + w * 8 + slot, hh);
    }
    bf16_t* OW = (bf16_t*)(a.ws + WS_OWIN);
#pragma unroll
    for (int p = 0; p < 4; ++p) { float lt = lr[p]; lt += __shfl_xor(lt, 16); lt += __shfl_xor(lt, 32); const float inv = lt > 0.f ? 1.f / lt : 0.f;
        const int q = qb * 64 + w * 8 + 2 * p + slot; bf16_t* d = OW + ((size_t)(b * SEQ + q)) * DM + g * 512 + h * 64 + 4 * kq;
#pragma unroll
        for (int md = 0; md < 4; ++md) { const f32x4 o = O[p][md] * inv; *(u32x2*)(d + 16 * md) = (u32x2){pk_bf16(o.x, o.y), pk_bf16(o.z, o.w)}; } }
    __syncthreads();
}

template <int NE> __device__ __forceinline__ void topk16(const unsigned (&key)[NE], unsigned long long (&sel)[NE], int lane) {
    unsigned T = 0u;
    for (int bit = 31; bit >= 0; --bit) { const unsigned cand = T | (1u << bit); int cnt = 0;
#pragma unroll
        for (int e = 0; e < NE; ++e) cnt += __popcll(__ballot(key[e] >= cand));
        if (cnt >= 16) T = cand; }
    if (T == 0u) {
#pragma unroll
        for (int e = 0; e < NE; ++e) sel[e] = __ballot(key[e] > 0u);
        return; }
    int ngt = 0;
#pragma unroll
    for (int e = 0; e < NE; ++e) ngt += __popcll(__ballot(key[e] > T));
    int need = 16 - ngt, prior = 0; const unsigned long long lt = (1ull << lane) - 1ull;
#pragma unroll
    for (int e = 0; e < NE; ++e) { const bool eq = key[e] == T; const unsigned long long em = __ballot(eq); const int rank = prior + __popcll(em & lt);
        sel[e] = __ballot(key[e] > T || (eq && rank < need)); prior += __popcll(em); }
}

__device__ __forceinline__ void nsa_unit(const Args& a, Frame& F, int b, int g, int qb) {
    LAS unsigned char* L = F.lds; const int tid = F.tid, lane = F.lane, w = F.wave, r16 = lane & 15, kq = lane >> 4, slot = r16 >> 3, h = r16 & 7, hh = g * 8 + h;
    const bf16_t* Kbg = (const bf16_t*)(a.ws + WS_KSL) + (size_t)b * SEQ * 128 + g * 64;
    const bf16_t* Vtbg = (const bf16_t*)(a.ws + WS_VSLT) + (size_t)(b * 2 + g) * 128 * 4096;
    const bf16_t* Qb = (const bf16_t*)(a.ws + WS_Q);
    LAS const float* XT = (LAS const float*)(L + AT_XT);
    LAS float* SCORE = (LAS float*)(L + AT_SCORE);
#pragma unroll
    for (int t = 0; t < 3; ++t) if (t <= qb) tile_dma(Kbg, Vtbg, t, L + AT_RING + t * STB, w, lane);
    { const u32x4* ks = (const u32x4*)((const bf16_t*)(a.ws + WS_KCMPP) + (size_t)(b * 2 + g) * 128 * 64);
      const u32x4* vs = (const u32x4*)((const bf16_t*)(a.ws + WS_VCMPT) + (size_t)(b * 2 + g) * 64 * 128);
#pragma unroll
      for (int i = 0; i < 2; ++i) { const int c = tid + 512 * i;
          *(LAS u32x4*)(L + AT_KCMP + swz_off(c >> 3, c & 7)) = ks[c];
          const int row = c >> 4, ch = c & 15; *(LAS u32x4*)(L + AT_VCMP + row * 256 + (((ch & 8) | ((ch ^ row) & 7)) << 4)) = vs[c]; } }
    build_xt(a, F, AT_XT, SEL_DMAX, SEL_NE, 1 << 30, g);
    bf16x8 Qf[4][2];
#pragma unroll
    for (int p = 0; p < 4; ++p) { const int q = qb * 64 + w * 8 + 2 * p + slot; const bf16_t* qp = Qb + ((size_t)(b * SEQ + q)) * DM + g * 512 + h * 64 + 8 * kq;
        Qf[p][0] = *(const bf16x8*)qp; Qf[p][1] = *(const bf16x8*)(qp + 32); }
    __syncthreads();
    const float* Gt = (const float*)(a.ws + WS_G);
    bf16_t* A2 = (bf16_t*)(a.ws + WS_A2);
    const int nmt = (qb + 16) >> 4;
#pragma unroll
    for (int p = 0; p < 4; ++p) {
        const int i = w * 8 + 2 * p + slot, q = qb * 64 + i;
        f32x4 S[8]; float mx = NEG_INF;
#pragma unroll
        for (int m = 0; m < 8; ++m) { S[m] = (f32x4){NEG_INF, NEG_INF, NEG_INF, NEG_INF};
            if (m < nmt) { f32x4 c = (f32x4){0.f, 0.f, 0.f, 0.f};
#pragma unroll
                for (int s = 0; s < 2; ++s) { const bf16x8 kf = *(const LAS bf16x8*)(L + AT_KCMP + swz_off(16 * m + r16, 4 * s + kq)); c = __builtin_amdgcn_mfma_f32_16x16x32_bf16(kf, Qf[p][s], c, 0, 0, 0); }
#pragma unroll
                for (int r = 0; r < 4; ++r) { const int jb = 16 * m + 4 * kq + r; const bool vis = (jb < qb) || (jb == qb && i == 63);
                    int d = 64 * (qb - jb) + i - 63; d = d < 0 ? 0 : (d > 128 ? 128 : d);
                    const float v = vis ? c[r] + XT[(SEL_DMAX - d) * 8 + h] : NEG_INF; S[m][r] = v; mx = fmaxf(mx, v); } } }
        mx = fmaxf(mx, __shfl_xor(mx, 16)); mx = fmaxf(mx, __shfl_xor(mx, 32));
        const float msafe = (mx == NEG_INF) ? 0.f : mx; float ps = 0.f;
#pragma unroll
        for (int m = 0; m < 8; ++m)
#pragma unroll
            for (int r = 0; r < 4; ++r) { const float pp = fexp2(S[m][r] - msafe); S[m][r] = pp; ps += pp; }
        ps += __shfl_xor(ps, 16); ps += __shfl_xor(ps, 32);
        const float inv = ps > 0.f ? 1.f / ps : 0.f;
#pragma unroll
        for (int m = 0; m < 8; ++m) { f32x4 pn = S[m] * inv; S[m] = pn;
            f32x4 im = pn;
#pragma unroll
            for (int r = 0; r < 4; ++r) { float v = im[r]; v += __shfl_xor(v, 1); v += __shfl_xor(v, 2); v += __shfl_xor(v, 4); im[r] = v; }
#pragma unroll
            for (int r = 0; r < 4; ++r) { const int jb = 16 * m + 4 * kq + r; const bool vis = (jb < qb) || (jb == qb && i == 63);
                im[r] = vis ? im[r] : (jb <= qb ? 2.0f : -1.0f); }
            if (h == 0) *(LAS f32x4*)(SCORE + i * 128 + 16 * m + 4 * kq) = im; }
        f32x4 oc[4];
#pragma unroll
        for (int md = 0; md < 4; ++md) oc[md] = (f32x4){0.f, 0.f, 0.f, 0.f};
#pragma unroll
        for (int s = 0; s < 4; ++s) if (2 * s < nmt) {
            const u32x4 wv = (u32x4){pk_bf16(S[2 * s][0], S[2 * s][1]), pk_bf16(S[2 * s][2], S[2 * s][3]), pk_bf16(S[2 * s + 1][0], S[2 * s + 1][1]), pk_bf16(S[2 * s + 1][2], S[2 * s + 1][3])};
            const bf16x8 pf = __builtin_bit_cast(bf16x8, wv);
#pragma unroll
            for (int md = 0; md < 4; ++md) { const int row = 16 * md + r16, ch = 4 * s + kq;
                const bf16x8 vf = *(const LAS bf16x8*)(L + AT_VCMP + row * 256 + (((ch & 8) | ((ch ^ row) & 7)) << 4));
                oc[md] = __builtin_amdgcn_mfma_f32_16x16x32_bf16(vf, pf, oc[md], 0, 0, 0); } }
        const float g0 = Gt[(size_t)(b * SEQ + q) * 48 + hh];
#pragma unroll
        for (int md = 0; md < 4; ++md) { const f32x4 o = oc[md] * g0;
            *(u32x2*)(A2 + (size_t)(b * SEQ + q) * DMIX + g * 512 + h * 64 + 4 * kq + 16 * md) = (u32x2){pk_bf16(o.x, o.y), pk_bf16(o.z, o.w)}; }
    }
    LDS_WAIT(); __builtin_amdgcn_wave_barrier(); asm volatile("" ::: "memory");
    unsigned long long mA[8], mB[8];
#pragma unroll
    for (int qq = 0; qq < 8; ++qq) { const int i = w * 8 + qq; const float sa = SCORE[i * 128 + lane], sb = SCORE[i * 128 + 64 + lane];
        unsigned key[2]; key[0] = sa >= 0.f ? __float_as_uint(sa) + 1u : 0u; key[1] = sb >= 0.f ? __float_as_uint(sb) + 1u : 0u;
        unsigned long long sel[2]; topk16<2>(key, sel, lane); mA[qq] = sel[0]; mB[qq] = sel[1]; }
    __syncthreads();
    LAS bf16x8* QL = (LAS bf16x8*)(L + AT_KCMP + w * 8192) + lane;
#pragma unroll
    for (int p = 0; p < 4; ++p) { QL[(p * 2) * 64] = Qf[p][0]; QL[(p * 2 + 1) * 64] = Qf[p][1]; }
    LDS_WAIT(); asm volatile("" ::: "memory");
    f32x4 O[4][4]; float mr[4], lr[4];
#pragma unroll
    for (int p = 0; p < 4; ++p) { mr[p] = NEG_INF; lr[p] = 0.f;
#pragma unroll
        for (int md = 0; md < 4; ++md) O[p][md] = (f32x4){0.f, 0.f, 0.f, 0.f}; }
    asm volatile("s_waitcnt vmcnt(0)" ::: "memory");
    for (int j = 0; j <= qb; ++j) {
        if (j >= 3) tile_wait((qb - j) < 2 ? (qb - j) : 2);
        asm volatile("s_waitcnt lgkmcnt(0)" ::: "memory"); __builtin_amdgcn_s_barrier(); asm volatile("" ::: "memory");
        if (j + 3 <= qb) tile_dma(Kbg, Vtbg, j + 3, L + AT_RING + ((j + 3) % NST) * STB, w, lane);
        LAS const unsigned char* Kt = L + AT_RING + (j % NST) * STB; LAS const unsigned char* Vt = Kt + 8192;
#pragma unroll
        for (int p = 0; p < 4; ++p) {
            const bool a0 = (((j < 64 ? mA[2 * p] : mB[2 * p]) >> (j & 63)) & 1ull) != 0ull, a1 = (((j < 64 ? mA[2 * p + 1] : mB[2 * p + 1]) >> (j & 63)) & 1ull) != 0ull;
            if (a0 || a1) { const int i = w * 8 + 2 * p + slot; bf16x8 qf[2]; qf[0] = QL[(p * 2) * 64]; qf[1] = QL[(p * 2 + 1) * 64];
                pair_tile<SEL_DMAX, true>(O[p], mr[p], lr[p], qf, Kt, Vt, XT, r16, kq, slot ? a1 : a0, 64 * (qb - j) + i, hh); } }
    }
    const bf16_t* OW = (const bf16_t*)(a.ws + WS_OWIN); const bf16_t* SZ = (const bf16_t*)(a.ws + WS_SZA);
#pragma unroll
    for (int p = 0; p < 4; ++p) { float lt = lr[p]; lt += __shfl_xor(lt, 16); lt += __shfl_xor(lt, 32);
        const int q = qb * 64 + w * 8 + 2 * p + slot; const size_t row = (size_t)(b * SEQ + q);
        const float g1 = Gt[row * 48 + 16 + hh], g2 = Gt[row * 48 + 32 + hh]; const float inv = lt > 0.f ? g1 / lt : 0.f;
        const int col = g * 512 + h * 64 + 4 * kq;
#pragma unroll
        for (int md = 0; md < 4; ++md) { const u32x2 ow = *(const u32x2*)(OW + row * DM + col + 16 * md), sz = *(const u32x2*)(SZ + row * DM + col + 16 * md);
            const u32x2 ocv = __builtin_nontemporal_load((const u32x2*)(A2 + row * DMIX + col + 16 * md));
            const f32x4 o = (f32x4){bflo(ocv.x), bfhi(ocv.x), bflo(ocv.y), bfhi(ocv.y)} + O[p][md] * inv + (f32x4){bflo(ow.x), bfhi(ow.x), bflo(ow.y), bfhi(ow.y)} * g2;
            const f32x4 r = o * (f32x4){bflo(sz.x), bfhi(sz.x), bflo(sz.y), bfhi(sz.y)};
            *(u32x2*)(A2 + row * DMIX + col + 16 * md) = (u32x2){pk_bf16(r.x, r.y), pk_bf16(r.z, r.w)}; } }
    __syncthreads();
}

constexpr int SU_KT = 0, SU_VT = 17408, SU_QS = 34816, SU_PW = 36864, SU_IMP = 38912, SU_BT = 47360, SU_SEL = 55616, SU_SCORE = 55808;
struct VSrc { const float* k; const float* v; bool ok; };
__device__ __forceinline__ float valu_tile(LAS const float* KT, LAS const float* VT, LAS const float* QSh, LAS float* PWh, int lane, bool ok, float bias, float& m, float& l, float& O) {
    float s = 0.f;
#pragma unroll 4
    for (int d4 = 0; d4 < 16; ++d4) { const f32x4 kk = *(const LAS f32x4*)(KT + lane * 68 + 4 * d4), qq = *(const LAS f32x4*)(QSh + 4 * d4); s += kk.x * qq.x + kk.y * qq.y + kk.z * qq.z + kk.w * qq.w; }
    s = ok ? s + bias : NEG_INF;
    const float mt = wave_max(s), mnew = fmaxf(m, mt), msafe = (mnew == NEG_INF) ? 0.f : mnew;
    const float alpha = fexp2(m - msafe), p = fexp2(s - msafe);
    l = l * alpha + wave_sum(p); m = mnew;
    PWh[lane] = p; LDS_WAIT(); __builtin_amdgcn_wave_barrier();
    float o = O * alpha;
#pragma unroll 4
    for (int k4 = 0; k4 < 16; ++k4) { const f32x4 pp = *(const LAS f32x4*)(PWh + 4 * k4);
        o += pp.x * VT[(4 * k4) * 68 + lane] + pp.y * VT[(4 * k4 + 1) * 68 + lane] + pp.z * VT[(4 * k4 + 2) * 68 + lane] + pp.w * VT[(4 * k4 + 3) * 68 + lane]; }
    O = o; LDS_WAIT(); __builtin_amdgcn_wave_barrier();
    return s;
}
struct VRegs { f32x4 k0, k1, v0, v1; };
__device__ __forceinline__ void vfetch(VRegs& r, const VSrc& s) {
    if (s.ok) { const f32x4* kp = (const f32x4*)s.k; const f32x4* vp = (const f32x4*)s.v; r.k0 = kp[0]; r.k1 = kp[1]; r.v0 = vp[0]; r.v1 = vp[1]; }
    else { r.k0 = r.k1 = r.v0 = r.v1 = (f32x4){0.f, 0.f, 0.f, 0.f}; }
}
__device__ __forceinline__ void vstore(const VRegs& r, LAS unsigned char* L, int tid) {
    LAS float* kd = (LAS float*)(L + SU_KT) + (tid >> 3) * 68 + (tid & 7) * 8; LAS float* vd = (LAS float*)(L + SU_VT) + (tid >> 3) * 68 + (tid & 7) * 8;
    *(LAS f32x4*)kd = r.k0; *(LAS f32x4*)(kd + 4) = r.k1; *(LAS f32x4*)vd = r.v0; *(LAS f32x4*)(vd + 4) = r.v1;
}
__device__ __forceinline__ void load_bt(const Args& a, Frame& F, int off) {
    const float* BT = (const float*)(a.ws + WS_BT); LAS float* d = (LAS float*)(F.lds + off);
    for (int i = F.tid; i < 129 * 16; i += 512) d[i] = BT[i];
}
__device__ __forceinline__ void sample_unit(const Args& a, Frame& F, int sb, int g, int t) {
    LAS unsigned char* L = F.lds; const int tid = F.tid, lane = F.lane, h = F.wave, hh = g * 8 + h, key = tid >> 3, c8 = tid & 7;
    const int qpos = PAST + t; const size_t row = (size_t)NPR + sb * 4 + t;
    LAS float* QSh = (LAS float*)(L + SU_QS) + h * 64; LAS float* PWh = (LAS float*)(L + SU_PW) + h * 64; LAS float* IMP = (LAS float*)(L + SU_IMP);
    LAS const float* BTl = (LAS const float*)(L + SU_BT); LAS int* SEL = (LAS int*)(L + SU_SEL); LAS float* SCORE = (LAS float*)(L + SU_SCORE);
    LAS const float* KT = (LAS const float*)(L + SU_KT); LAS const float* VT = (LAS const float*)(L + SU_VT);
    load_bt(a, F, SU_BT);
    QSh[lane] = bf2f(((const bf16_t*)(a.ws + WS_Q))[row * DM + g * 512 + h * 64 + lane]);
    VRegs vr; VSrc src;
    const float* kc = (const float*)(a.ws + WS_KCMPS) + (size_t)(sb * 2 + g) * 256 * 64; const float* vc = (const float*)(a.ws + WS_VCMPS) + (size_t)(sb * 2 + g) * 256 * 64;
    float mc = NEG_INF, lc = 0.f, oc = 0.f, sc[4];
    src.k = kc + (size_t)key * 64 + c8 * 8; src.v = vc + (size_t)key * 64 + c8 * 8; src.ok = true; vfetch(vr, src);
    __syncthreads();
#pragma unroll
    for (int tl = 0; tl < 4; ++tl) {
        vstore(vr, L, tid); __syncthreads();
        if (tl < 3) { src.k = kc + (size_t)(64 * (tl + 1) + key) * 64 + c8 * 8; src.v = vc + (size_t)(64 * (tl + 1) + key) * 64 + c8 * 8; vfetch(vr, src); }
        int d = qpos - (64 * (64 * tl + lane) + 63); d = d > 128 ? 128 : d;
        sc[tl] = valu_tile(KT, VT, QSh, PWh, lane, true, BTl[d * 16 + hh], mc, lc, oc);
        __syncthreads();
    }
    { const float inv = 1.f / lc;
#pragma unroll
      for (int tl = 0; tl < 4; ++tl) IMP[h * 264 + 64 * tl + lane] = fexp2(sc[tl] - mc) * inv;
      oc *= inv; }
    __syncthreads();
    if (tid < 256) { float s = 0.f;
#pragma unroll
        for (int hq = 0; hq < 8; ++hq) s += IMP[hq * 264 + tid]; SCORE[tid] = s; }
    if (tid == 256) SCORE[256] = 2.0f;
    __syncthreads();
    if (h == 0) {
        unsigned keyv[5];
#pragma unroll
        for (int e = 0; e < 4; ++e) { const float s = SCORE[64 * e + lane]; keyv[e] = s >= 0.f ? __float_as_uint(s) + 1u : 0u; }
        keyv[4] = (lane == 0) ? __float_as_uint(SCORE[256]) + 1u : 0u;
        unsigned long long sel[5]; topk16<5>(keyv, sel, lane);
        int base = 0;
#pragma unroll
        for (int e = 0; e < 5; ++e) { const bool on = (sel[e] >> lane) & 1ull; const int pos = base + __popcll(sel[e] & ((1ull << lane) - 1ull)); if (on && pos < 16) SEL[pos] = 64 * e + lane; base += __popcll(sel[e]); }
        if (lane == 0) SEL[16] = base < 16 ? base : 16;
    }
    __syncthreads();
    const int nsel = SEL[16];
    float ms = NEG_INF, ls = 0.f, os = 0.f;
    auto sel_src = [&](int n) { const int idx = SEL[n]; VSrc s;
        if (idx < 256) { const int page = a.page_table[sb * 128 + (idx >> 1)]; const size_t off = (((size_t)page * 128 + (idx & 1) * 64 + key) * 2 + g) * 64 + c8 * 8; s.k = a.cache_k_slc + off; s.v = a.cache_v_slc + off; s.ok = true; }
        else { const size_t off = ((size_t)(sb * 4 + (key & 3)) * 2 + g) * 64 + c8 * 8; s.k = a.out + O_SKC + 2 * SZ_SKV + off; s.v = a.out + O_SKC + 3 * SZ_SKV + off; s.ok = key < 4; }
        return s; };
    if (nsel > 0) { src = sel_src(0); vfetch(vr, src); }
    for (int n = 0; n < nsel; ++n) {
        vstore(vr, L, tid); __syncthreads();
        const int idx = SEL[n];
        if (n + 1 < nsel) { src = sel_src(n + 1); vfetch(vr, src); }
        int d = qpos - (64 * idx + lane); const bool ok = d >= 0; d = d < 0 ? 0 : (d > 128 ? 128 : d);
        (void)valu_tile(KT, VT, QSh, PWh, lane, ok, BTl[d * 16 + hh], ms, ls, os);
        __syncthreads();
    }
    float mw = NEG_INF, lw = 0.f, ow = 0.f;
    auto win_src = [&](int n) { VSrc s;
        if (n < 8) { const size_t off = (((size_t)sb * 512 + 64 * n + key) * 2 + g) * 64 + c8 * 8; s.k = a.cache_k_win + off; s.v = a.cache_v_win + off; s.ok = true; }
        else { const size_t off = (((size_t)sb * 512 + 508 + (key & 3)) * 2 + g) * 64 + c8 * 8; s.k = a.out + O_SKW + off; s.v = a.out + O_SKW + SZ_SW + off; s.ok = key < 4; }
        return s; };
    src = win_src(0); vfetch(vr, src);
    for (int n = 0; n < 9; ++n) {
        vstore(vr, L, tid); __syncthreads();
        if (n + 1 < 9) { src = win_src(n + 1); vfetch(vr, src); }
        int d; bool ok;
        if (n < 8) { const int r = 64 * n + lane; d = 512 + t - r; ok = r >= t; } else { d = t - lane; ok = lane <= t; }
        d = d < 0 ? 0 : (d > 128 ? 128 : d);
        (void)valu_tile(KT, VT, QSh, PWh, lane, ok, BTl[d * 16 + hh], mw, lw, ow);
        __syncthreads();
    }
    const float* Gt = (const float*)(a.ws + WS_G) + row * 48;
    const float o = Gt[hh] * oc + Gt[16 + hh] * (ls > 0.f ? os / ls : 0.f) + Gt[32 + hh] * (lw > 0.f ? ow / lw : 0.f);
    const int col = g * 512 + h * 64 + lane;
    const float sz = bf2f(((const bf16_t*)(a.ws + WS_SZA))[row * DM + col]);
    ((bf16_t*)(a.ws + WS_A2))[row * DMIX + col] = (bf16_t)(pk_bf16(o * sz, 0.f) & 0xffffu);
    __syncthreads();
}

constexpr int NPHASE = 7;
__global__ void __launch_bounds__(512, 2) fwd(Args a) {
    extern __shared__ __attribute__((aligned(16))) unsigned char lds_raw[];
    Frame F; F.lds = (LAS unsigned char*)lds_raw; F.tid = threadIdx.x; F.lane = F.tid & 63; F.wave = __builtin_amdgcn_readfirstlane(F.tid >> 6); F.G = gridDim.x; F.bid = blockIdx.x;
    for (int u = F.tid; u < (LDS_BYTES - LDS_CTL) / 4; u += 512) ((LAS unsigned*)(F.lds + LDS_CTL))[u] = 0u;
    __syncthreads();
    unsigned* ctl = (unsigned*)(a.ws + WS_CTL);
    XcdBarrier bar = xcd_barrier_post(ctl + 4096, (volatile LAS unsigned*)(F.lds + LDS_CTL));
    const int lo = a.ph_lo, hi = a.ph_hi;
#define IN(k) (lo <= (k) && (k) < hi)
#define SEAM(k) do { if (IN(k) && IN((k) + 1)) xcd_barrier(bar); } while (0)
    const int vcu = (F.G % 8 == 0) ? (F.bid % 8) * (F.G / 8) + F.bid / 8 : F.bid;
    if (IN(0)) { p0a(a, F); }
    SEAM(0);
    if (IN(1)) {
        p0b_rows(a, F);
        for (int u = F.bid; u < 256; u += F.G) compress_unit<0>(a, F, u >> 7, u & 127);
    }
    SEAM(1);
    if (IN(2)) {
        pg8::Gemm g{(const bf16_t*)(a.ws + WS_H), (const bf16_t*)(a.ws + WS_WINT), MROWS, NIN_PAD, DM};
        pg8::StaticOrder S; S.init(MROWS, NIN_PAD, F.G, F.bid);
        EpiIn E{a.out, a.ws};
        pg8::gemm_phase<EpiIn, pg8::StaticOrder, true, true>(F.lds, g, S, E);
    }
    SEAM(2);
    if (IN(3)) {
        for (int u = F.bid; u < 16; u += F.G) compress_unit<1>(a, F, u >> 3, u & 7);
        for (int u = vcu; u < 256; u += F.G) sample_unit(a, F, u >> 3, (u >> 2) & 1, u & 3);
        for (int u = vcu; u < 1024; u += F.G) { const int v = u & 255, k = u >> 8, s = v & 31; const int qb = k == 0 ? s : (k == 1 ? 63 - s : (k == 2 ? 64 + s : 127 - s));
            win_unit(a, F, v >> 6, (v >> 5) & 1, qb); }
        conv_rows(a, F); a2_zero_pad(a, F);
    }
    SEAM(3);
    if (IN(4)) {
        for (int u = vcu; u < 1024; u += F.G) { const int v = u & 255, k = u >> 8, s = v & 31; const int qb = k == 0 ? s : (k == 1 ? 63 - s : (k == 2 ? 64 + s : 127 - s));
            nsa_unit(a, F, v >> 6, (v >> 5) & 1, qb); }
    }
    SEAM(4);
    if (IN(5)) {
        pg8::Gemm g{(const bf16_t*)(a.ws + WS_A2), (const bf16_t*)(a.ws + WS_WOUTT), MROWS, DM, DMIX};
        pg8::StaticOrder S; S.init(MROWS, DM, F.G, F.bid);
        EpiOut E{a.out, a.ws, a.x_prompt, a.x_sample};
        pg8::gemm_phase<EpiOut, pg8::StaticOrder, true, true>(F.lds, g, S, E);
    }
    SEAM(5);
    if (IN(6)) { p5_rows(a, F); }
#undef IN
#undef SEAM
}

#ifndef MK_PER_PHASE
#define MK_PER_PHASE 0
#endif
extern "C" void kernel_launch(void* const* d_in, const int* in_sizes, int n_in, void* d_out, int out_size, void* d_ws, size_t ws_size, hipStream_t stream) {
    static int grid = 0;
    if (grid == 0) {
        if (n_in != 26 || (size_t)out_size != O_END || ws_size < WS_END) { fprintf(stderr, "kernel_launch: unexpected shapes: n_in %d out %d ws %zu\n", n_in, out_size, ws_size); grid = -1; return; }
        int dev = 0, cus = 0, per_cu = 0;
        if (hipGetDevice(&dev) != hipSuccess || hipDeviceGetAttribute(&cus, hipDeviceAttributeMultiprocessorCount, dev) != hipSuccess) { grid = -1; return; }
        if (hipFuncSetAttribute((const void*)fwd, hipFuncAttributeMaxDynamicSharedMemorySize, LDS_BYTES) != hipSuccess) { fprintf(stderr, "kernel_launch: hipFuncSetAttribute failed\n"); grid = -1; return; }
        if (hipOccupancyMaxActiveBlocksPerMultiprocessor(&per_cu, (const void*)fwd, 512, LDS_BYTES) != hipSuccess || per_cu < 1) { fprintf(stderr, "kernel_launch: occupancy query says %d\n", per_cu); }
        (void)hipGetLastError();
        grid = cus;
    }
    if (grid < 0) return;
    (void)hipMemsetAsync((char*)d_ws + WS_CTL, 0, CTL_ZERO_BYTES, stream);
    Args a{};
    a.x_prompt = (const float*)d_in[0]; a.x_sample = (const float*)d_in[1];
    a.cache_k_cmp = (const float*)d_in[2]; a.cache_v_cmp = (const float*)d_in[3]; a.cache_k_slc = (const float*)d_in[4]; a.cache_v_slc = (const float*)d_in[5];
    a.cache_k_win = (const float*)d_in[6]; a.cache_v_win = (const float*)d_in[7]; a.state_conv = (const float*)d_in[8]; a.page_table = (const int*)d_in[9];
    a.c_prompt = (const float*)d_in[10]; a.c_sample = (const float*)d_in[11]; a.ada_w = (const float*)d_in[12]; a.ada_b = (const float*)d_in[13]; a.norm_g = (const float*)d_in[14]; a.w_in = (const float*)d_in[15];
    a.cmp_pe_k = (const float*)d_in[16]; a.cmp_w1_k = (const float*)d_in[17]; a.cmp_w2_k = (const float*)d_in[18]; a.cmp_pe_v = (const float*)d_in[19]; a.cmp_w1_v = (const float*)d_in[20]; a.cmp_w2_v = (const float*)d_in[21];
    a.conv_w = (const float*)d_in[22]; a.w_out = (const float*)d_in[23]; a.rel_bias = (const float*)d_in[24]; a.final_g = (const float*)d_in[25];
    a.out = (float*)d_out; a.ws = (unsigned char*)d_ws;
#if MK_PER_PHASE
    for (int p = 0; p < NPHASE; ++p) { a.ph_lo = p; a.ph_hi = p + 1; hipLaunchKernelGGL(fwd, dim3(grid), dim3(512), LDS_BYTES, stream, a); }
#else
    a.ph_lo = 0; a.ph_hi = NPHASE;
    hipLaunchKernelGGL(fwd, dim3(grid), dim3(512), LDS_BYTES, stream, a);
#endif
#ifdef PROBE_REPEAT_PHASE
    a.ph_lo = PROBE_REPEAT_PHASE; a.ph_hi = PROBE_REPEAT_PHASE + 1;
    hipLaunchKernelGGL(fwd, dim3(grid), dim3(512), LDS_BYTES, stream, a);
#endif
    const hipError_t le = hipPeekAtLastError();
    if (le != hipSuccess) fprintf(stderr, "kernel_launch: launch failed: %s\n", hipGetErrorName(le));
}
```

Before: 2.320 ms.

## Add lazy softmax rescaling, hoist LDS loads, batch top-k, use permlane/DPP reductions

Flash-attention tile helpers now skip the running-max update and output rescale unless a new max exceeds the running max by a threshold. K, V and bias fragments are loaded from LDS earlier so the loads overlap MFMA work. Cross-lane max/sum reductions switch from shuffles to permlane16/32 swaps and DPP adds. Top-k selection runs its bitwise threshold search over four queries at once to improve ILP. The lazy rescale could overflow or lose precision if score ranges exceed the threshold, and the hoisted loads raise register pressure.

```diff
diff --git a/kernel.hip b/kernel.hip
--- a/kernel.hip
+++ b/kernel.hip
@@ -80,6 +80,21 @@
 __device__ __forceinline__ float wave_max(float v) {
 #pragma unroll
     for (int o = 1; o < 64; o <<= 1) v = fmaxf(v, __shfl_xor(v, o));
+    return v;
+}
+
+__device__ __forceinline__ float xmax_16_32(float m) {
+    auto a = __builtin_amdgcn_permlane16_swap(__float_as_uint(m), __float_as_uint(m), false, false); m = fmaxf(__uint_as_float(a[0]), __uint_as_float(a[1]));
+    auto b = __builtin_amdgcn_permlane32_swap(__float_as_uint(m), __float_as_uint(m), false, false); return fmaxf(__uint_as_float(b[0]), __uint_as_float(b[1]));
+}
+__device__ __forceinline__ float xsum_16_32(float m) {
+    auto a = __builtin_amdgcn_permlane16_swap(__float_as_uint(m), __float_as_uint(m), false, false); m = __uint_as_float(a[0]) + __uint_as_float(a[1]);
+    auto b = __builtin_amdgcn_permlane32_swap(__float_as_uint(m), __float_as_uint(m), false, false); return __uint_as_float(b[0]) + __uint_as_float(b[1]);
+}
+__device__ __forceinline__ float dpp_sum8(float v) {
+    v += __uint_as_float(__builtin_amdgcn_update_dpp(0, __float_as_uint(v), 0xB1, 0xf, 0xf, false));
+    v += __uint_as_float(__builtin_amdgcn_update_dpp(0, __float_as_uint(v), 0x4E, 0xf, 0xf, false));
+    v += __uint_as_float(__builtin_amdgcn_update_dpp(0, __float_as_uint(v), 0x141, 0xf, 0xf, false));
     return v;
 }
 #define LDS_WAIT() asm volatile("s_waitcnt lgkmcnt(0)" ::: "memory")
@@ -670,94 +685,122 @@
     const float* BT = (const float*)(a.ws + WS_BT); LAS float* d = (LAS float*)(F.lds + off);
     for (int i = F.tid; i < NE * 8; i += 512) { const int dd = DMAX - (i >> 3); d[i] = (dd < 0 || dd > DLIM) ? NEG_INF : BT[(dd > 128 ? 128 : dd) * 16 + g * 8 + (i & 7)]; }
 }
+constexpr float LAZY_THR = 20.f;
 template <int DMAX, bool COLSEL>
 __device__ __forceinline__ void pair_tile(f32x4 (&O)[4], float& mrun, float& lrun, const bf16x8 (&Qf)[2], LAS const unsigned char* Kt, LAS const unsigned char* Vt,
                                           LAS const float* XT, int r16, int kq, bool colsel, int dbase, int hh) {
-    f32x4 S[4];
-#pragma unroll
-    for (int m = 0; m < 4; ++m) { S[m] = (f32x4){0.f, 0.f, 0.f, 0.f};
-#pragma unroll
-        for (int s = 0; s < 2; ++s) { const bf16x8 kf = *(const LAS bf16x8*)(Kt + swz_off(16 * m + r16, 4 * s + kq)); S[m] = __builtin_amdgcn_mfma_f32_16x16x32_bf16(kf, Qf[s], S[m], 0, 0, 0); } }
     const int dbc = dbase < DMAX ? dbase : DMAX;
     LAS const float* bp = XT + (4 * kq - dbc + DMAX) * 8 + (hh & 7);
-    const float cadd = (COLSEL && !colsel) ? NEG_INF : 0.f;
-    float mx = NEG_INF;
+    bf16x8 kf[4][2], vf[4][2]; f32x4 bs[4];
 #pragma unroll
     for (int m = 0; m < 4; ++m)
 #pragma unroll
-        for (int r = 0; r < 4; ++r) { float v = S[m][r] + bp[(16 * m + r) * 8]; if (COLSEL) v += cadd; S[m][r] = v; mx = fmaxf(mx, v); }
-    mx = fmaxf(mx, __shfl_xor(mx, 16)); mx = fmaxf(mx, __shfl_xor(mx, 32));
-    const float mnew = fmaxf(mrun, mx), msafe = (mnew == NEG_INF) ? 0.f : mnew;
-    const float alpha = fexp2(mrun - msafe);
-    float ps = 0.f;
+        for (int s = 0; s < 2; ++s) kf[m][s] = *(const LAS bf16x8*)(Kt + swz_off(16 * m + r16, 4 * s + kq));
 #pragma unroll
     for (int m = 0; m < 4; ++m)
 #pragma unroll
-        for (int r = 0; r < 4; ++r) { const float p = fexp2(S[m][r] - msafe); S[m][r] = p; ps += p; }
-    lrun = lrun * alpha + ps; mrun = mnew;
-    if (__any(alpha != 1.f)) {
-#pragma unroll
-        for (int md = 0; md < 4; ++md) O[md] = O[md] * alpha; }
+        for (int r = 0; r < 4; ++r) bs[m][r] = bp[(16 * m + r) * 8];
+    asm volatile("" ::: "memory");
+    f32x4 S[4];
+#pragma unroll
+    for (int m = 0; m < 4; ++m) { S[m] = __builtin_amdgcn_mfma_f32_16x16x32_bf16(kf[m][0], Qf[0], (f32x4){0.f, 0.f, 0.f, 0.f}, 0, 0, 0); S[m] = __builtin_amdgcn_mfma_f32_16x16x32_bf16(kf[m][1], Qf[1], S[m], 0, 0, 0); }
+#pragma unroll
+    for (int md = 0; md < 4; ++md)
+#pragma unroll
+        for (int s = 0; s < 2; ++s) vf[md][s] = *(const LAS bf16x8*)(Vt + swz_off(16 * md + r16, 4 * s + kq));
+    asm volatile("" ::: "memory");
+    float mx4[4];
+#pragma unroll
+    for (int m = 0; m < 4; ++m) { S[m] = S[m] + bs[m];
+        mx4[m] = fmaxf(fmaxf(S[m][0], S[m][1]), fmaxf(S[m][2], S[m][3])); }
+    float mx = fmaxf(fmaxf(mx4[0], mx4[1]), fmaxf(mx4[2], mx4[3]));
+    if (COLSEL && !colsel) mx = NEG_INF;
+    if (__any(mx > mrun + LAZY_THR)) {
+        mx = xmax_16_32(mx);
+        const float mnew = fmaxf(mrun, mx), msafe = (mnew == NEG_INF) ? 0.f : mnew;
+        const float alpha = fexp2(mrun - msafe);
+        lrun *= alpha; mrun = mnew;
+#pragma unroll
+        for (int md = 0; md < 4; ++md) O[md] = O[md] * alpha;
+    }
+    const float mref = (COLSEL && !colsel) ? __builtin_inff() : ((mrun == NEG_INF) ? 0.f : mrun);
+    float ps4[4];
+#pragma unroll
+    for (int m = 0; m < 4; ++m) {
+#pragma unroll
+        for (int r = 0; r < 4; ++r) S[m][r] = fexp2(S[m][r] - mref);
+        ps4[m] = (S[m][0] + S[m][1]) + (S[m][2] + S[m][3]); }
+    lrun += (ps4[0] + ps4[1]) + (ps4[2] + ps4[3]);
     bf16x8 Pf[2];
 #pragma unroll
     for (int s = 0; s < 2; ++s) { const u32x4 w = (u32x4){pk_bf16(S[2 * s][0], S[2 * s][1]), pk_bf16(S[2 * s][2], S[2 * s][3]), pk_bf16(S[2 * s + 1][0], S[2 * s + 1][1]), pk_bf16(S[2 * s + 1][2], S[2 * s + 1][3])};
         Pf[s] = __builtin_bit_cast(bf16x8, w); }
 #pragma unroll
-    for (int md = 0; md < 4; ++md)
-#pragma unroll
-        for (int s = 0; s < 2; ++s) { const bf16x8 vf = *(const LAS bf16x8*)(Vt + swz_off(16 * md + r16, 4 * s + kq)); O[md] = __builtin_amdgcn_mfma_f32_16x16x32_bf16(vf, Pf[s], O[md], 0, 0, 0); }
+    for (int md = 0; md < 4; ++md) { O[md] = __builtin_amdgcn_mfma_f32_16x16x32_bf16(vf[md][0], Pf[0], O[md], 0, 0, 0); O[md] = __builtin_amdgcn_mfma_f32_16x16x32_bf16(vf[md][1], Pf[1], O[md], 0, 0, 0); }
 }
 
 template <int DMAX>
 __device__ __forceinline__ void quad_tile(f32x4 (&O)[4][4], float (&mrun)[4], float (&lrun)[4], LAS const bf16x8* QL, LAS const unsigned char* Kt, LAS const unsigned char* Vt,
                                           LAS const float* XT, int r16, int kq, int dbase0, int hh) {
     bf16x8 Pf[4][2];
-    {
-        bf16x8 kf[4][2];
-#pragma unroll
-        for (int m = 0; m < 4; ++m)
-#pragma unroll
-            for (int s = 0; s < 2; ++s) kf[m][s] = *(const LAS bf16x8*)(Kt + swz_off(16 * m + r16, 4 * s + kq));
-        LAS const float* bp3 = XT + (4 * kq - dbase0 - 6 + DMAX) * 8 + (hh & 7);
-#pragma unroll
-        for (int p = 0; p < 4; ++p) {
-            f32x4 S[4]; float mx = NEG_INF; const bf16x8 q0 = QL[(p * 2) * 64], q1 = QL[(p * 2 + 1) * 64];
-#pragma unroll
-            for (int m = 0; m < 4; ++m) { S[m] = __builtin_amdgcn_mfma_f32_16x16x32_bf16(kf[m][0], q0, (f32x4){0.f, 0.f, 0.f, 0.f}, 0, 0, 0); S[m] = __builtin_amdgcn_mfma_f32_16x16x32_bf16(kf[m][1], q1, S[m], 0, 0, 0); }
+    bf16x8 kf[4][2], vf[4][2];
+    LAS const float* bp3 = XT + (4 * kq - dbase0 - 6 + DMAX) * 8 + (hh & 7);
+#pragma unroll
+    for (int m = 0; m < 4; ++m)
+#pragma unroll
+        for (int s = 0; s < 2; ++s) kf[m][s] = *(const LAS bf16x8*)(Kt + swz_off(16 * m + r16, 4 * s + kq));
+    f32x4 bs[2][4]; bf16x8 qn[2][2];
+#pragma unroll
+    for (int m = 0; m < 4; ++m)
+#pragma unroll
+        for (int r = 0; r < 4; ++r) bs[0][m][r] = bp3[(16 * m + r + 6) * 8];
+    qn[0][0] = QL[0]; qn[0][1] = QL[64];
+    asm volatile("" ::: "memory");
+#pragma unroll
+    for (int p = 0; p < 4; ++p) {
+        if (p < 3) {
 #pragma unroll
             for (int m = 0; m < 4; ++m)
 #pragma unroll
-                for (int r = 0; r < 4; ++r) { const float v = S[m][r] + bp3[(16 * m + r + 6 - 2 * p) * 8]; S[m][r] = v; mx = fmaxf(mx, v); }
-            mx = fmaxf(mx, __shfl_xor(mx, 16)); mx = fmaxf(mx, __shfl_xor(mx, 32));
+                for (int r = 0; r < 4; ++r) bs[(p + 1) & 1][m][r] = bp3[(16 * m + r + 6 - 2 * (p + 1)) * 8];
+            qn[(p + 1) & 1][0] = QL[((p + 1) * 2) * 64]; qn[(p + 1) & 1][1] = QL[((p + 1) * 2 + 1) * 64];
+        }
+        asm volatile("" ::: "memory");
+        f32x4 S[4];
+#pragma unroll
+        for (int m = 0; m < 4; ++m) { S[m] = __builtin_amdgcn_mfma_f32_16x16x32_bf16(kf[m][0], qn[p & 1][0], (f32x4){0.f, 0.f, 0.f, 0.f}, 0, 0, 0); S[m] = __builtin_amdgcn_mfma_f32_16x16x32_bf16(kf[m][1], qn[p & 1][1], S[m], 0, 0, 0); }
+        float mx4[4];
+#pragma unroll
+        for (int m = 0; m < 4; ++m) { S[m] = S[m] + bs[p & 1][m]; mx4[m] = fmaxf(fmaxf(S[m][0], S[m][1]), fmaxf(S[m][2], S[m][3])); }
+        float mx = fmaxf(fmaxf(mx4[0], mx4[1]), fmaxf(mx4[2], mx4[3]));
+        if (__any(mx > mrun[p] + LAZY_THR)) {
+            mx = xmax_16_32(mx);
             const float mnew = fmaxf(mrun[p], mx), msafe = (mnew == NEG_INF) ? 0.f : mnew;
             const float alpha = fexp2(mrun[p] - msafe);
-            float ps = 0.f;
-#pragma unroll
-            for (int m = 0; m < 4; ++m)
-#pragma unroll
-                for (int r = 0; r < 4; ++r) { const float pr = fexp2(S[m][r] - msafe); S[m][r] = pr; ps += pr; }
-            lrun[p] = lrun[p] * alpha + ps; mrun[p] = mnew;
-            if (__any(alpha != 1.f)) {
-#pragma unroll
-                for (int md = 0; md < 4; ++md) O[p][md] = O[p][md] * alpha; }
-#pragma unroll
-            for (int s = 0; s < 2; ++s) { const u32x4 w = (u32x4){pk_bf16(S[2 * s][0], S[2 * s][1]), pk_bf16(S[2 * s][2], S[2 * s][3]), pk_bf16(S[2 * s + 1][0], S[2 * s + 1][1]), pk_bf16(S[2 * s + 1][2], S[2 * s + 1][3])};
-                Pf[p][s] = __builtin_bit_cast(bf16x8, w); }
+            lrun[p] *= alpha; mrun[p] = mnew;
+#pragma unroll
+            for (int md = 0; md < 4; ++md) O[p][md] = O[p][md] * alpha;
         }
-    }
-    __builtin_amdgcn_sched_barrier(0);
-    {
-        bf16x8 vf[4][2];
-#pragma unroll
-        for (int md = 0; md < 4; ++md)
-#pragma unroll
-            for (int s = 0; s < 2; ++s) vf[md][s] = *(const LAS bf16x8*)(Vt + swz_off(16 * md + r16, 4 * s + kq));
-#pragma unroll
-        for (int p = 0; p < 4; ++p)
-#pragma unroll
-            for (int md = 0; md < 4; ++md) { O[p][md] = __builtin_amdgcn_mfma_f32_16x16x32_bf16(vf[md][0], Pf[p][0], O[p][md], 0, 0, 0); O[p][md] = __builtin_amdgcn_mfma_f32_16x16x32_bf16(vf[md][1], Pf[p][1], O[p][md], 0, 0, 0); }
-    }
-    __builtin_amdgcn_sched_barrier(0);
+        const float mref = (mrun[p] == NEG_INF) ? 0.f : mrun[p];
+        float ps4[4];
+#pragma unroll
+        for (int m = 0; m < 4; ++m) {
+#pragma unroll
+            for (int r = 0; r < 4; ++r) S[m][r] = fexp2(S[m][r] - mref);
+            ps4[m] = (S[m][0] + S[m][1]) + (S[m][2] + S[m][3]); }
+        lrun[p] += (ps4[0] + ps4[1]) + (ps4[2] + ps4[3]);
+#pragma unroll
+        for (int s = 0; s < 2; ++s) { const u32x4 w = (u32x4){pk_bf16(S[2 * s][0], S[2 * s][1]), pk_bf16(S[2 * s][2], S[2 * s][3]), pk_bf16(S[2 * s + 1][0], S[2 * s + 1][1]), pk_bf16(S[2 * s + 1][2], S[2 * s + 1][3])};
+            Pf[p][s] = __builtin_bit_cast(bf16x8, w); }
+    }
+#pragma unroll
+    for (int md = 0; md < 4; ++md)
+#pragma unroll
+        for (int s = 0; s < 2; ++s) vf[md][s] = *(const LAS bf16x8*)(Vt + swz_off(16 * md + r16, 4 * s + kq));
+#pragma unroll
+    for (int p = 0; p < 4; ++p)
+#pragma unroll
+        for (int md = 0; md < 4; ++md) { O[p][md] = __builtin_amdgcn_mfma_f32_16x16x32_bf16(vf[md][0], Pf[p][0], O[p][md], 0, 0, 0); O[p][md] = __builtin_amdgcn_mfma_f32_16x16x32_bf16(vf[md][1], Pf[p][1], O[p][md], 0, 0, 0); }
 }
 
 constexpr int AT_RING = 0;
@@ -777,7 +820,7 @@
     const bf16_t* Qb = (const bf16_t*)(a.ws + WS_Q);
     LAS const float* XT = (LAS const float*)(L + WIN_XT);
     const int j0 = qb >= 8 ? qb - 8 : 0;
-#pragma unroll
+#pragma nounroll
     for (int t = 0; t < 3; ++t) if (j0 + t <= qb) tile_dma(Kbg, Vtbg, j0 + t, L + AT_RING + t * STB, w, lane);
     build_xt(a, F, WIN_XT, WIN_DMAX, WIN_NE, 512, g);
     LAS bf16x8* QL = (LAS bf16x8*)(L + WIN_QL + w * 8192) + lane;
@@ -799,30 +842,39 @@
     }
     bf16_t* OW = (bf16_t*)(a.ws + WS_OWIN);
 #pragma unroll
-    for (int p = 0; p < 4; ++p) { float lt = lr[p]; lt += __shfl_xor(lt, 16); lt += __shfl_xor(lt, 32); const float inv = lt > 0.f ? 1.f / lt : 0.f;
+    for (int p = 0; p < 4; ++p) { const float lt = xsum_16_32(lr[p]); const float inv = lt > 0.f ? 1.f / lt : 0.f;
         const int q = qb * 64 + w * 8 + 2 * p + slot; bf16_t* d = OW + ((size_t)(b * SEQ + q)) * DM + g * 512 + h * 64 + 4 * kq;
 #pragma unroll
         for (int md = 0; md < 4; ++md) { const f32x4 o = O[p][md] * inv; *(u32x2*)(d + 16 * md) = (u32x2){pk_bf16(o.x, o.y), pk_bf16(o.z, o.w)}; } }
     __syncthreads();
 }
 
-template <int NE> __device__ __forceinline__ void topk16(const unsigned (&key)[NE], unsigned long long (&sel)[NE], int lane) {
-    unsigned T = 0u;
-    for (int bit = 31; bit >= 0; --bit) { const unsigned cand = T | (1u << bit); int cnt = 0;
-#pragma unroll
-        for (int e = 0; e < NE; ++e) cnt += __popcll(__ballot(key[e] >= cand));
-        if (cnt >= 16) T = cand; }
-    if (T == 0u) {
-#pragma unroll
-        for (int e = 0; e < NE; ++e) sel[e] = __ballot(key[e] > 0u);
-        return; }
-    int ngt = 0;
-#pragma unroll
-    for (int e = 0; e < NE; ++e) ngt += __popcll(__ballot(key[e] > T));
-    int need = 16 - ngt, prior = 0; const unsigned long long lt = (1ull << lane) - 1ull;
-#pragma unroll
-    for (int e = 0; e < NE; ++e) { const bool eq = key[e] == T; const unsigned long long em = __ballot(eq); const int rank = prior + __popcll(em & lt);
-        sel[e] = __ballot(key[e] > T || (eq && rank < need)); prior += __popcll(em); }
+template <int NE, int NQ> __device__ __forceinline__ void topk16(const unsigned (&key)[NQ][NE], unsigned long long (&sel)[NQ][NE], int lane) {
+    unsigned T[NQ];
+#pragma unroll
+    for (int q = 0; q < NQ; ++q) T[q] = 0u;
+    for (int bit = 31; bit >= 0; --bit) {
+#pragma unroll
+        for (int q = 0; q < NQ; ++q) { const unsigned cand = T[q] | (1u << bit); int cnt = 0;
+#pragma unroll
+            for (int e = 0; e < NE; ++e) cnt += __popcll(__ballot(key[q][e] >= cand));
+            if (cnt >= 16) T[q] = cand; } }
+    const unsigned long long lt = (1ull << lane) - 1ull;
+#pragma unroll
+    for (int q = 0; q < NQ; ++q) {
+        if (T[q] == 0u) {
+#pragma unroll
+            for (int e = 0; e < NE; ++e) sel[q][e] = __ballot(key[q][e] > 0u);
+        } else {
+            int ngt = 0;
+#pragma unroll
+            for (int e = 0; e < NE; ++e) ngt += __popcll(__ballot(key[q][e] > T[q]));
+            const int need = 16 - ngt; int prior = 0;
+#pragma unroll
+            for (int e = 0; e < NE; ++e) { const bool eq = key[q][e] == T[q]; const unsigned long long em = __ballot(eq); const int rank = prior + __popcll(em & lt);
+                sel[q][e] = __ballot(key[q][e] > T[q] || (eq && rank < need)); prior += __popcll(em); }
+        }
+    }
 }
 
 __device__ __forceinline__ void nsa_unit(const Args& a, Frame& F, int b, int g, int qb) {
@@ -832,7 +884,7 @@
     const bf16_t* Qb = (const bf16_t*)(a.ws + WS_Q);
     LAS const float* XT = (LAS const float*)(L + AT_XT);
     LAS float* SCORE = (LAS float*)(L + AT_SCORE);
-#pragma unroll
+#pragma nounroll
     for (int t = 0; t < 3; ++t) if (t <= qb) tile_dma(Kbg, Vtbg, t, L + AT_RING + t * STB, w, lane);
     { const u32x4* ks = (const u32x4*)((const bf16_t*)(a.ws + WS_KCMPP) + (size_t)(b * 2 + g) * 128 * 64);
       const u32x4* vs = (const u32x4*)((const bf16_t*)(a.ws + WS_VCMPT) + (size_t)(b * 2 + g) * 64 * 128);
@@ -862,19 +914,19 @@
                 for (int r = 0; r < 4; ++r) { const int jb = 16 * m + 4 * kq + r; const bool vis = (jb < qb) || (jb == qb && i == 63);
                     int d = 64 * (qb - jb) + i - 63; d = d < 0 ? 0 : (d > 128 ? 128 : d);
                     const float v = vis ? c[r] + XT[(SEL_DMAX - d) * 8 + h] : NEG_INF; S[m][r] = v; mx = fmaxf(mx, v); } } }
-        mx = fmaxf(mx, __shfl_xor(mx, 16)); mx = fmaxf(mx, __shfl_xor(mx, 32));
+        mx = xmax_16_32(mx);
         const float msafe = (mx == NEG_INF) ? 0.f : mx; float ps = 0.f;
 #pragma unroll
         for (int m = 0; m < 8; ++m)
 #pragma unroll
             for (int r = 0; r < 4; ++r) { const float pp = fexp2(S[m][r] - msafe); S[m][r] = pp; ps += pp; }
-        ps += __shfl_xor(ps, 16); ps += __shfl_xor(ps, 32);
+        ps = xsum_16_32(ps);
         const float inv = ps > 0.f ? 1.f / ps : 0.f;
 #pragma unroll
         for (int m = 0; m < 8; ++m) { f32x4 pn = S[m] * inv; S[m] = pn;
             f32x4 im = pn;
 #pragma unroll
-            for (int r = 0; r < 4; ++r) { float v = im[r]; v += __shfl_xor(v, 1); v += __shfl_xor(v, 2); v += __shfl_xor(v, 4); im[r] = v; }
+            for (int r = 0; r < 4; ++r) im[r] = dpp_sum8(im[r]);
 #pragma unroll
             for (int r = 0; r < 4; ++r) { const int jb = 16 * m + 4 * kq + r; const bool vis = (jb < qb) || (jb == qb && i == 63);
                 im[r] = vis ? im[r] : (jb <= qb ? 2.0f : -1.0f); }
@@ -898,9 +950,13 @@
     LDS_WAIT(); __builtin_amdgcn_wave_barrier(); asm volatile("" ::: "memory");
     unsigned long long mA[8], mB[8];
 #pragma unroll
-    for (int qq = 0; qq < 8; ++qq) { const int i = w * 8 + qq; const float sa = SCORE[i * 128 + lane], sb = SCORE[i * 128 + 64 + lane];
-        unsigned key[2]; key[0] = sa >= 0.f ? __float_as_uint(sa) + 1u : 0u; key[1] = sb >= 0.f ? __float_as_uint(sb) + 1u : 0u;
-        unsigned long long sel[2]; topk16<2>(key, sel, lane); mA[qq] = sel[0]; mB[qq] = sel[1]; }
+    for (int qh = 0; qh < 2; ++qh) { unsigned key[4][2]; unsigned long long sel[4][2];
+#pragma unroll
+        for (int qq = 0; qq < 4; ++qq) { const int i = w * 8 + 4 * qh + qq; const float sa = SCORE[i * 128 + lane], sb = SCORE[i * 128 + 64 + lane];
+            key[qq][0] = sa >= 0.f ? __float_as_uint(sa) + 1u : 0u; key[qq][1] = sb >= 0.f ? __float_as_uint(sb) + 1u : 0u; }
+        topk16<2, 4>(key, sel, lane);
+#pragma unroll
+        for (int qq = 0; qq < 4; ++qq) { mA[4 * qh + qq] = sel[qq][0]; mB[4 * qh + qq] = sel[qq][1]; } }
     __syncthreads();
     LAS bf16x8* QL = (LAS bf16x8*)(L + AT_KCMP + w * 8192) + lane;
 #pragma unroll
@@ -925,7 +981,7 @@
     }
     const bf16_t* OW = (const bf16_t*)(a.ws + WS_OWIN); const bf16_t* SZ = (const bf16_t*)(a.ws + WS_SZA);
 #pragma unroll
-    for (int p = 0; p < 4; ++p) { float lt = lr[p]; lt += __shfl_xor(lt, 16); lt += __shfl_xor(lt, 32);
+    for (int p = 0; p < 4; ++p) { const float lt = xsum_16_32(lr[p]);
         const int q = qb * 64 + w * 8 + 2 * p + slot; const size_t row = (size_t)(b * SEQ + q);
         const float g1 = Gt[row * 48 + 16 + hh], g2 = Gt[row * 48 + 32 + hh]; const float inv = lt > 0.f ? g1 / lt : 0.f;
         const int col = g * 512 + h * 64 + 4 * kq;
@@ -934,7 +990,8 @@
             const u32x2 ocv = __builtin_nontemporal_load((const u32x2*)(A2 + row * DMIX + col + 16 * md));
             const f32x4 o = (f32x4){bflo(ocv.x), bfhi(ocv.x), bflo(ocv.y), bfhi(ocv.y)} + O[p][md] * inv + (f32x4){bflo(ow.x), bfhi(ow.x), bflo(ow.y), bfhi(ow.y)} * g2;
             const f32x4 r = o * (f32x4){bflo(sz.x), bfhi(sz.x), bflo(sz.y), bfhi(sz.y)};
-            *(u32x2*)(A2 + row * DMIX + col + 16 * md) = (u32x2){pk_bf16(r.x, r.y), pk_bf16(r.z, r.w)}; } }
+            *(u32x2*)(A2 + row * DMIX + col + 16 * md) = (u32x2){pk_bf16(r.x, r.y), pk_bf16(r.z, r.w)}; }
+        asm volatile("" ::: "memory"); }
     __syncthreads();
 }
 
@@ -1001,14 +1058,14 @@
     if (tid == 256) SCORE[256] = 2.0f;
     __syncthreads();
     if (h == 0) {
-        unsigned keyv[5];
-#pragma unroll
-        for (int e = 0; e < 4; ++e) { const float s = SCORE[64 * e + lane]; keyv[e] = s >= 0.f ? __float_as_uint(s) + 1u : 0u; }
-        keyv[4] = (lane == 0) ? __float_as_uint(SCORE[256]) + 1u : 0u;
-        unsigned long long sel[5]; topk16<5>(keyv, sel, lane);
+        unsigned keyv[1][5];
+#pragma unroll
+        for (int e = 0; e < 4; ++e) { const float s = SCORE[64 * e + lane]; keyv[0][e] = s >= 0.f ? __float_as_uint(s) + 1u : 0u; }
+        keyv[0][4] = (lane == 0) ? __float_as_uint(SCORE[256]) + 1u : 0u;
+        unsigned long long sel[1][5]; topk16<5, 1>(keyv, sel, lane);
         int base = 0;
 #pragma unroll
-        for (int e = 0; e < 5; ++e) { const bool on = (sel[e] >> lane) & 1ull; const int pos = base + __popcll(sel[e] & ((1ull << lane) - 1ull)); if (on && pos < 16) SEL[pos] = 64 * e + lane; base += __popcll(sel[e]); }
+        for (int e = 0; e < 5; ++e) { const bool on = (sel[0][e] >> lane) & 1ull; const int pos = base + __popcll(sel[0][e] & ((1ull << lane) - 1ull)); if (on && pos < 16) SEL[pos] = 64 * e + lane; base += __popcll(sel[0][e]); }
         if (lane == 0) SEL[16] = base < 16 ? base : 16;
     }
     __syncthreads();
```

Measured after the change: 2.026 ms. 1.15x faster.
